# Kernel tuning notes

Measured on AMD Instinct MI355X. Metric: run time of the kernel, lower is better.

## Reference

```python
"""Two layers of a bidirectional hybrid encoder trunk with Hymba-style parallel head groups.

Inputs:
  x               (BATCH, SEQ, D_MODEL) float32 residual stream
  meta_tokens     (N_META, D_MODEL) learned meta tokens prepended before layer 0
  rel_bias_table  (N_BUCKETS, A_HEADS) T5 relative-position bias, shared by all layers
  per-layer parameters stacked on a leading DEPTH axis
Output:
  (BATCH, SEQ, D_MODEL): final RMSNorm of the residual stream, meta positions dropped.

Each layer: h += W_out [ RMSNorm_a(A(u)) * silu(g_a) || RMSNorm_b(B(u)) * silu(g_b) ],  u = RMSNorm(h)
  A = windowed GQA (+-128 tokens, meta tokens always visible, per-head sink logit, T5 bias)
  B = multi-head latent attention (low-rank q / kv latents, decoupled rotary key), dense bidirectional
"""
import math
import jax, jax.numpy as jnp
from jax import lax
import numpy as np

D_MODEL = 1024
BATCH = 16
SEQ = 2048
DEPTH = 2

N_META = 16
BLOCK = 128
WINDOW = 128
A_HEADS = 8
A_KV_HEADS = 2
A_HEAD_DIM = 64
A_WIDTH = A_HEADS * A_HEAD_DIM
B_HEADS = 8
B_NOPE_DIM = 64
B_ROPE_DIM = 32
B_V_DIM = 64
B_WIDTH = B_HEADS * B_V_DIM
Q_LORA_RANK = 256
KV_LORA_RANK = 128
MIX_WIDTH = A_WIDTH + B_WIDTH
IN_SIZES = (A_WIDTH, A_KV_HEADS * A_HEAD_DIM, A_KV_HEADS * A_HEAD_DIM, A_WIDTH,
            Q_LORA_RANK, KV_LORA_RANK, B_ROPE_DIM, B_WIDTH)
IN_WIDTH = 2 * A_WIDTH + 2 * A_KV_HEADS * A_HEAD_DIM + Q_LORA_RANK + KV_LORA_RANK + B_ROPE_DIM + B_WIDTH
N_BUCKETS = 32
MAX_DISTANCE = 128
ROPE_THETA = 10000.0
EPS = 1e-6


def rms_norm(x, g):
    xf = x.astype(jnp.float32)
    y = xf * lax.rsqrt(jnp.mean(xf * xf, axis=-1, keepdims=True) + EPS)
    return (y * g.astype(jnp.float32)).astype(x.dtype)


def t5_bucket(rel):
    """Bidirectional T5 bucket of rel = key_pos - query_pos (int32)."""
    nb = N_BUCKETS // 2
    max_exact = nb // 2
    ret = jnp.where(rel > 0, nb, 0)
    n = jnp.abs(rel)
    nf = jnp.maximum(n, 1).astype(jnp.float32)
    large = max_exact + (jnp.log(nf / max_exact) / math.log(MAX_DISTANCE / max_exact)
                         * (nb - max_exact)).astype(jnp.int32)
    large = jnp.minimum(large, nb - 1)
    return ret + jnp.where(n < max_exact, n, large)


def rel_bias(table, q_pos, k_pos):
    """q_pos (..., Q), k_pos (..., K) -> bias (..., H, Q, K) float32."""
    b = t5_bucket(k_pos[..., None, :] - q_pos[..., :, None])
    return jnp.moveaxis(table.astype(jnp.float32)[b], -1, -3)


def softmax_with_sink(logits, sink, mask):
    """logits (..., H, Q, K) f32; sink (H,) extra per-head logit absorbing probability mass."""
    logits = jnp.where(mask, logits, -jnp.inf)
    s = sink.astype(jnp.float32)[:, None, None]
    m = jnp.maximum(jnp.max(logits, axis=-1, keepdims=True), s)
    e = jnp.exp(logits - m)
    return e / (jnp.sum(e, axis=-1, keepdims=True) + jnp.exp(s - m))


def apply_rope(x, cos, sin):
    x1, x2 = jnp.split(x.astype(jnp.float32), 2, axis=-1)
    return jnp.concatenate([x1 * cos - x2 * sin, x2 * cos + x1 * sin], axis=-1).astype(x.dtype)


def window_attention(q, k, v, sink, table):
    """q (B, L, A_HEADS, dh); k, v (B, L, A_KV_HEADS, dh); L = N_META + S. Returns (B, L, A_WIDTH)."""
    B, L = q.shape[0], q.shape[1]
    S = L - N_META
    nb = S // BLOCK
    g = A_HEADS // A_KV_HEADS
    dh = A_HEAD_DIM
    scale = dh ** -0.5
    q = q.reshape(B, L, A_KV_HEADS, g, dh)
    qm, qr = q[:, :N_META], q[:, N_META:]
    km, kr = k[:, :N_META], k[:, N_META:]
    vm, vr = v[:, :N_META], v[:, N_META:]

    qb = qr.reshape(B, nb, BLOCK, A_KV_HEADS, g, dh)
    pad = ((0, 0), (BLOCK, BLOCK), (0, 0), (0, 0))

    def band(t, tm):
        tp = jnp.pad(t, pad).reshape(B, nb + 2, BLOCK, A_KV_HEADS, dh)
        tb = jnp.concatenate([tp[:, :-2], tp[:, 1:-1], tp[:, 2:]], axis=2)
        tmb = jnp.broadcast_to(tm[:, None], (B, nb, N_META, A_KV_HEADS, dh))
        return jnp.concatenate([tmb, tb], axis=2)

    kb, vb = band(kr, km), band(vr, vm)
    blk = jnp.arange(nb)[:, None]
    q_idx = blk * BLOCK + jnp.arange(BLOCK)[None, :]
    k_idx = (blk - 1) * BLOCK + jnp.arange(3 * BLOCK)[None, :]
    valid = ((k_idx[:, None, :] >= 0) & (k_idx[:, None, :] < S)
             & (jnp.abs(q_idx[:, :, None] - k_idx[:, None, :]) <= WINDOW))
    mask = jnp.concatenate([jnp.ones((nb, BLOCK, N_META), bool), valid], axis=-1)
    q_pos = N_META + q_idx
    k_pos = jnp.concatenate([jnp.broadcast_to(jnp.arange(N_META)[None], (nb, N_META)), N_META + k_idx], axis=-1)
    bias = rel_bias(table, q_pos, k_pos)
    logits = jnp.einsum('bnqhgd,bnkhd->bnhgqk', qb, kb).astype(jnp.float32) * scale
    logits = logits.reshape(B, nb, A_HEADS, BLOCK, N_META + 3 * BLOCK) + bias[None]
    p = softmax_with_sink(logits, sink, mask[None, :, None]).astype(v.dtype)
    p = p.reshape(B, nb, A_KV_HEADS, g, BLOCK, N_META + 3 * BLOCK)
    out_r = jnp.einsum('bnhgqk,bnkhd->bnqhgd', p, vb).reshape(B, S, A_WIDTH)

    km2 = jnp.concatenate([km, kr[:, :BLOCK]], axis=1)
    vm2 = jnp.concatenate([vm, vr[:, :BLOCK]], axis=1)
    qp = jnp.arange(N_META)
    kp = jnp.arange(N_META + BLOCK)
    mmask = jnp.abs(kp[None, :] - qp[:, None]) <= WINDOW
    mbias = rel_bias(table, qp, kp)
    ml = jnp.einsum('bqhgd,bkhd->bhgqk', qm, km2).astype(jnp.float32) * scale
    ml = ml.reshape(B, A_HEADS, N_META, N_META + BLOCK) + mbias[None]
    mp = softmax_with_sink(ml, sink, mmask).astype(v.dtype).reshape(B, A_KV_HEADS, g, N_META, N_META + BLOCK)
    out_m = jnp.einsum('bhgqk,bkhd->bqhgd', mp, vm2).reshape(B, N_META, A_WIDTH)
    return jnp.concatenate([out_m, out_r], axis=1)


def mla_attention(q_nope, q_rope, k_nope, k_rope, v):
    """q_nope/k_nope (B,L,H,64), q_rope (B,L,H,32), k_rope (B,L,32) shared by heads, v (B,L,H,64).
    Dense bidirectional attention swept over 128-query blocks. Returns (B, L, B_WIDTH)."""
    B, L = q_nope.shape[0], q_nope.shape[1]
    S = L - N_META
    nb = S // BLOCK
    scale = (B_NOPE_DIM + B_ROPE_DIM) ** -0.5

    def attend(qn, qr):
        logits = (jnp.einsum('bqhd,bkhd->bhqk', qn, k_nope)
                  + jnp.einsum('bqhd,bkd->bhqk', qr, k_rope)).astype(jnp.float32) * scale
        p = jax.nn.softmax(logits, axis=-1).astype(v.dtype)
        return jnp.einsum('bhqk,bkhd->bqhd', p, v)

    out_m = attend(q_nope[:, :N_META], q_rope[:, :N_META]).reshape(B, N_META, B_WIDTH)
    qn_b = jnp.moveaxis(q_nope[:, N_META:].reshape(B, nb, BLOCK, B_HEADS, B_NOPE_DIM), 1, 0)
    qr_b = jnp.moveaxis(q_rope[:, N_META:].reshape(B, nb, BLOCK, B_HEADS, B_ROPE_DIM), 1, 0)
    out_r = lax.map(lambda a: attend(a[0], a[1]), (qn_b, qr_b))
    out_r = jnp.moveaxis(out_r, 0, 1).reshape(B, S, B_WIDTH)
    return jnp.concatenate([out_m, out_r], axis=1)


def hybrid_layer(h, norm_in, w_in, sink_a, norm_q_lat, w_uq, norm_kv_lat, w_ukv,
                 norm_out_a, norm_out_b, w_out, rel_table, cos, sin):
    B, L = h.shape[0], h.shape[1]
    u = rms_norm(h, norm_in)
    proj = jnp.einsum('bld,de->ble', u, w_in)
    offsets = np.cumsum(IN_SIZES)[:-1].tolist()
    qa, ka, va, ga, cq, ckv, kr, gb = jnp.split(proj, offsets, axis=-1)

    ya = window_attention(qa.reshape(B, L, A_HEADS, A_HEAD_DIM),
                          ka.reshape(B, L, A_KV_HEADS, A_HEAD_DIM),
                          va.reshape(B, L, A_KV_HEADS, A_HEAD_DIM), sink_a, rel_table)

    q = jnp.einsum('blr,re->ble', rms_norm(cq, norm_q_lat), w_uq).reshape(B, L, B_HEADS, B_NOPE_DIM + B_ROPE_DIM)
    q_nope, q_rope = q[..., :B_NOPE_DIM], q[..., B_NOPE_DIM:]
    q_rope = apply_rope(q_rope, cos[:, None], sin[:, None])
    kv = jnp.einsum('blr,re->ble', rms_norm(ckv, norm_kv_lat), w_ukv).reshape(B, L, B_HEADS, B_NOPE_DIM + B_V_DIM)
    k_nope, vb = kv[..., :B_NOPE_DIM], kv[..., B_NOPE_DIM:]
    k_rope = apply_rope(kr, cos, sin)
    yb = mla_attention(q_nope, q_rope, k_nope, k_rope, vb)

    y = jnp.concatenate([rms_norm(ya, norm_out_a) * jax.nn.silu(ga),
                         rms_norm(yb, norm_out_b) * jax.nn.silu(gb)], axis=-1)
    return h + jnp.einsum('ble,ed->bld', y, w_out)


def setup_inputs(seed: int = 0) -> dict:
    key = jax.random.key(seed)
    ks = jax.random.split(key, 16)
    f32 = jnp.float32
    nrm = lambda k, s, sc: jax.random.normal(k, s, f32) * sc
    gain = lambda k, s: 1.0 + 0.1 * jax.random.normal(k, s, f32)
    return {
        "x": nrm(ks[0], (BATCH, SEQ, D_MODEL), 1.0),
        "meta_tokens": nrm(ks[1], (N_META, D_MODEL), 1.0),
        "rel_bias_table": nrm(ks[2], (N_BUCKETS, A_HEADS), 0.5),
        "norm_in": gain(ks[3], (DEPTH, D_MODEL)),
        "w_in": nrm(ks[4], (DEPTH, D_MODEL, IN_WIDTH), D_MODEL ** -0.5),
        "sink_a": nrm(ks[5], (DEPTH, A_HEADS), 0.5),
        "norm_q_lat": gain(ks[6], (DEPTH, Q_LORA_RANK)),
        "w_uq": nrm(ks[7], (DEPTH, Q_LORA_RANK, B_HEADS * (B_NOPE_DIM + B_ROPE_DIM)), Q_LORA_RANK ** -0.5),
        "norm_kv_lat": gain(ks[8], (DEPTH, KV_LORA_RANK)),
        "w_ukv": nrm(ks[9], (DEPTH, KV_LORA_RANK, B_HEADS * (B_NOPE_DIM + B_V_DIM)), KV_LORA_RANK ** -0.5),
        "norm_out_a": gain(ks[10], (DEPTH, A_WIDTH)),
        "norm_out_b": gain(ks[11], (DEPTH, B_WIDTH)),
        "w_out": nrm(ks[12], (DEPTH, MIX_WIDTH, D_MODEL), MIX_WIDTH ** -0.5),
        "norm_final": gain(ks[13], (D_MODEL,)),
    }


def reference(x, meta_tokens, rel_bias_table, norm_in, w_in, sink_a, norm_q_lat, w_uq,
              norm_kv_lat, w_ukv, norm_out_a, norm_out_b, w_out, norm_final):
    B = x.shape[0]
    meta = jnp.broadcast_to(meta_tokens.astype(x.dtype)[None], (B, N_META, D_MODEL))
    h = jnp.concatenate([meta, x], axis=1)
    L = h.shape[1]
    half = B_ROPE_DIM // 2
    freqs = ROPE_THETA ** (-jnp.arange(half, dtype=jnp.float32) / half)
    ang = jnp.arange(L, dtype=jnp.float32)[:, None] * freqs[None, :]
    cos, sin = jnp.cos(ang), jnp.sin(ang)
    for i in range(DEPTH):
        h = hybrid_layer(h, norm_in[i], w_in[i], sink_a[i], norm_q_lat[i], w_uq[i], norm_kv_lat[i],
                         w_ukv[i], norm_out_a[i], norm_out_b[i], w_out[i], rel_bias_table, cos, sin)
    return rms_norm(h[:, N_META:], norm_final)
```

## Files before the change

kernel.hip:

```cpp
#include <hip/hip_runtime.h>
#include <hip/hip_cooperative_groups.h>
#include <cstdio>
#include <cstdint>
namespace cg = cooperative_groups;

#ifndef PROBE_REP
#define PROBE_REP 0
#endif
#ifndef PROBE_ABL
#define PROBE_ABL 0
#endif
#ifndef USE_CG_SYNC
#define USE_CG_SYNC 0
#endif
constexpr int DM = 1024, NBATCH = 16, SEQ = 2048, NMETA = 16, LTOK = SEQ + NMETA, MROWS = NBATCH * LTOK;
constexpr int MPAD = MROWS + 256;
constexpr int INW = 2208, N1 = 2304;
constexpr int NTHREADS = 512;
constexpr float EPS = 1e-6f;
constexpr float LOG2E = 1.4426950408889634f;
constexpr float QA_SCALE = 0.125f * LOG2E;
constexpr float QB_SCALE = 0.10206207261596577f * LOG2E;
constexpr int BIASW = 4128;

typedef unsigned short bf16_t;
typedef float nt_f4 __attribute__((ext_vector_type(4)));
typedef unsigned int u32;

__device__ __forceinline__ float bf2f(bf16_t v) { return __uint_as_float(((u32)v) << 16); }
__device__ __forceinline__ bf16_t f2bf(float f) { u32 u = __float_as_uint(f); u = (u + 0x7fffu + ((u >> 16) & 1u)) >> 16; return (bf16_t)u; }

constexpr size_t al256(size_t x) { return (x + 255) & ~(size_t)255; }
constexpr size_t OFF_CTL = 0;
constexpr size_t CTL_BYTES = 32768;
constexpr size_t OFF_COS = CTL_BYTES;
constexpr size_t OFF_SIN = OFF_COS + al256((size_t)LTOK * 16 * 4);
constexpr size_t OFF_BIAS = OFF_SIN + al256((size_t)LTOK * 16 * 4);
constexpr size_t OFF_A2T = OFF_BIAS + al256((size_t)8 * BIASW * 4);
constexpr size_t OFF_SSQH = OFF_A2T + al256((size_t)2 * 2560 * 4);
constexpr size_t OFF_SSQY = OFF_SSQH + al256((size_t)16 * MROWS * 4);
constexpr size_t OFF_SSQC = OFF_SSQY + al256((size_t)32 * MROWS * 4);
constexpr size_t OFF_W1T = OFF_SSQC + al256((size_t)8 * MROWS * 4);
constexpr size_t OFF_W2QT = OFF_W1T + al256((size_t)2 * N1 * 1024 * 2);
constexpr size_t OFF_W3T = OFF_W2QT + al256((size_t)2 * 1792 * 256 * 2);
constexpr size_t OFF_H = OFF_W3T + al256((size_t)2 * 1024 * 1024 * 2);
constexpr size_t OFF_QA = OFF_H + al256((size_t)MPAD * 1024 * 2);
constexpr size_t OFF_KA = OFF_QA + al256((size_t)MPAD * 512 * 2);
constexpr size_t OFF_VA = OFF_KA + al256((size_t)MPAD * 128 * 2);
constexpr size_t OFF_GAS = OFF_VA + al256((size_t)MPAD * 128 * 2);
constexpr size_t OFF_GBS = OFF_GAS + al256((size_t)MPAD * 512 * 2);
constexpr size_t OFF_CQ = OFF_GBS + al256((size_t)MPAD * 512 * 2);
constexpr size_t OFF_QBN = OFF_CQ + al256((size_t)MPAD * 512 * 2);
constexpr size_t OFF_QBR = OFF_QBN + al256((size_t)MPAD * 512 * 2);
constexpr size_t OFF_KNB = OFF_QBR + al256((size_t)MPAD * 256 * 2);
constexpr size_t OFF_VB = OFF_KNB + al256((size_t)MPAD * 512 * 2);
constexpr size_t OFF_Y = OFF_VB + al256((size_t)MPAD * 512 * 2);
constexpr size_t WS_END = OFF_Y + al256((size_t)MPAD * 1024 * 2);

struct Params {
    const float* x; const float* meta; const float* relb; const float* norm_in; const float* w_in; const float* sink; const float* norm_q; const float* w_uq;
    const float* norm_kv; const float* w_ukv; const float* norm_oa; const float* norm_ob; const float* w_out; const float* norm_f;
    float* out; unsigned char* ws;
};

struct Bufs {
    unsigned char* ws;
#define BUF_F(name, off) __device__ __forceinline__ float* name() const { return (float*)(ws + (off)); }
#define BUF_H(name, off) __device__ __forceinline__ bf16_t* name() const { return (bf16_t*)(ws + (off)); }
    BUF_F(cosT, OFF_COS) BUF_F(sinT, OFF_SIN) BUF_F(bias, OFF_BIAS) BUF_F(ssqh, OFF_SSQH) BUF_F(ssqy, OFF_SSQY) BUF_F(ssqc, OFF_SSQC)
    BUF_H(w1t, OFF_W1T) BUF_H(w2, OFF_W2QT) BUF_H(w3t, OFF_W3T) BUF_H(H, OFF_H) BUF_H(QA, OFF_QA) BUF_H(KA, OFF_KA) BUF_H(VA, OFF_VA)
    BUF_H(GAS, OFF_GAS) BUF_H(GBS, OFF_GBS) BUF_H(CQX, OFF_CQ) BUF_H(QBN, OFF_QBN) BUF_H(QBR, OFF_QBR) BUF_H(KNB, OFF_KNB) BUF_H(VB, OFF_VB) BUF_H(Y, OFF_Y)
#undef BUF_F
#undef BUF_H
};
__device__ __forceinline__ Bufs make_bufs(unsigned char* ws) { Bufs b; b.ws = ws; return b; }

__device__ __forceinline__ float wave_sum(float v) {
#pragma unroll
    for (int o = 1; o < 64; o <<= 1) v += __shfl_xor(v, o);
    return v;
}
__device__ __forceinline__ int t5_bucket(int rel) {
    const int ret = rel > 0 ? 16 : 0; const int n = rel < 0 ? -rel : rel;
    int b;
    if (n < 8) b = n;
    else b = n >= 91 ? 15 : n >= 64 ? 14 : n >= 46 ? 13 : n >= 32 ? 12 : n >= 23 ? 11 : n >= 16 ? 10 : n >= 12 ? 9 : 8;
    return ret + b;
}

__device__ __forceinline__ void transpose_item(const float* W, int ldw, const float* gain, int k0, int kvalid, int srcbase, bool perm, bool zero, bf16_t* WT, int Kd, int n0, float* scr, int lane) {
#pragma unroll 4
    for (int i = 0; i < 32; ++i) {
        const int kk = 2 * i + (lane >> 5), c = lane & 31, k = k0 + kk;
        float v = 0.f;
        if (!zero && k < kvalid) { const int sc = srcbase + (perm ? ((c >> 1) + 16 * (c & 1)) : c); v = W[(size_t)k * ldw + sc]; if (gain) v *= gain[k]; }
        scr[kk * 33 + c] = v;
    }
    __builtin_amdgcn_s_waitcnt(0xc07f); asm volatile("" ::: "memory");
    const int c8 = lane & 7;
#pragma unroll
    for (int j = 0; j < 4; ++j) {
        const int n = (lane >> 3) + 8 * j; const float* s = scr + (8 * c8) * 33 + n;
        uint4 o;
        o.x = (u32)f2bf(s[0 * 33]) | ((u32)f2bf(s[1 * 33]) << 16); o.y = (u32)f2bf(s[2 * 33]) | ((u32)f2bf(s[3 * 33]) << 16);
        o.z = (u32)f2bf(s[4 * 33]) | ((u32)f2bf(s[5 * 33]) << 16); o.w = (u32)f2bf(s[6 * 33]) | ((u32)f2bf(s[7 * 33]) << 16);
        *(uint4*)(WT + (size_t)(n0 + n) * Kd + k0 + 8 * c8) = o;
    }
    __builtin_amdgcn_s_waitcnt(0xc07f); asm volatile("" ::: "memory");
}

__device__ __forceinline__ void phase_prologue(const Params& p, const Bufs& B, float* lds) {
    const int tid = threadIdx.x, lane = tid & 63, wave = tid >> 6;
    const int gw = blockIdx.x * 8 + wave, NGW = gridDim.x * 8;
    float* scr = lds + wave * (64 * 33);
    constexpr int I1 = 16 * 72;
    constexpr int I2 = 4 * 24;
    constexpr int I3 = 4 * 32;
    constexpr int I4 = 16 * 32;
    constexpr int IL = I1 + I2 + I3 + I4;
    for (int it = gw; it < 2 * IL; it += NGW) {
        const int l = it / IL; int r = it % IL;
        if (r < I1) {
            const int kb = r / 72, nb = r % 72, n0 = nb * 32;
            int srcbase = 0; bool perm = false, zero = false;
            if (n0 < 1280) srcbase = n0;
            else if (n0 < 1792) srcbase = 1696 + (n0 - 1280);
            else if (n0 < 2048) srcbase = 1280 + (n0 - 1792);
            else { const int j = n0 - 2048; if (j < 128) srcbase = 1536 + j; else if (j < 160) { srcbase = 1664; perm = true; } else zero = true; }
            transpose_item(p.w_in + (size_t)l * 1024 * INW, INW, p.norm_in + l * 1024, kb * 64, 1024, srcbase, perm, zero, B.w1t() + (size_t)l * N1 * 1024, 1024, n0, scr, lane);
            continue;
        }
        r -= I1;
        if (r < I2) {
            const int kb = r / 24, nb = r % 24, n0 = nb * 32;
            int srcbase; bool perm = false;
            if (n0 < 512) { const int h = n0 / 64, d0 = n0 % 64; srcbase = 96 * h + d0; }
            else { const int h = (n0 - 512) / 32; srcbase = 96 * h + 64; perm = true; }
            transpose_item(p.w_uq + (size_t)l * 256 * 768, 768, p.norm_q + l * 256, kb * 64, 256, srcbase, perm, false, B.w2() + (size_t)l * 1792 * 256, 256, n0, scr, lane);
            continue;
        }
        r -= I2;
        if (r < I3) {
            const int kb = r / 32, nb = r % 32, n0 = nb * 32;
            int srcbase;
            if (n0 < 512) { const int h = n0 / 64, d0 = n0 % 64; srcbase = 128 * h + d0; }
            else { const int j = n0 - 512, h = j / 64, d0 = j % 64; srcbase = 128 * h + 64 + d0; }
            transpose_item(p.w_ukv + (size_t)l * 128 * 1024, 1024, p.norm_kv + l * 128, kb * 64, 128, srcbase, false, false, B.w2() + (size_t)l * 1792 * 256 + (size_t)768 * 256, 256, n0, scr, lane);
            continue;
        }
        r -= I3;
        {
            const int kb = r / 32, nb = r % 32, n0 = nb * 32;
            transpose_item(p.w_out + (size_t)l * 1024 * 1024, 1024, nullptr, kb * 64, 1024, n0, false, false, B.w3t() + (size_t)l * 1024 * 1024, 1024, n0, scr, lane);
        }
    }
    for (int r0 = gw * 4; r0 < MROWS; r0 += NGW * 4) {
        float4 v[4][4];
#pragma unroll
        for (int q = 0; q < 4; ++q) {
            const int r = r0 + q, b = r / LTOK, pp = r % LTOK;
            const float* src = pp < NMETA ? p.meta + (size_t)pp * DM : p.x + ((size_t)b * SEQ + (pp - NMETA)) * DM;
#pragma unroll
            for (int j = 0; j < 4; ++j) { const nt_f4 t_ = __builtin_nontemporal_load((const nt_f4*)(src + j * 256 + lane * 4)); v[q][j] = make_float4(t_.x, t_.y, t_.z, t_.w); }
        }
#pragma unroll
        for (int q = 0; q < 4; ++q) {
            const int r = r0 + q; float s = 0.f;
#pragma unroll
            for (int j = 0; j < 4; ++j) {
                const float4 w = v[q][j];
                s += w.x * w.x + w.y * w.y + w.z * w.z + w.w * w.w;
                uint2 o; o.x = (u32)f2bf(w.x) | ((u32)f2bf(w.y) << 16); o.y = (u32)f2bf(w.z) | ((u32)f2bf(w.w) << 16);
                *(uint2*)(B.H() + (size_t)r * DM + j * 256 + lane * 4) = o;
            }
            s = wave_sum(s);
            if (lane < 16) B.ssqh()[(size_t)lane * MROWS + r] = lane == 0 ? s : 0.f;
        }
    }
    const int gt = blockIdx.x * NTHREADS + tid, NGT = gridDim.x * NTHREADS;
    if (gt < 1024) ((unsigned*)(p.ws + OFF_CTL))[gt] = 0u;
    for (int i = gt; i < 64 * 512 / 8; i += NGT) ((uint4*)(B.VB() + (size_t)MROWS * 512))[i] = make_uint4(0u, 0u, 0u, 0u);
    for (int i = gt; i < LTOK * 16; i += NGT) {
        const int pos = i >> 4, j = i & 15;
        const float freq = exp2f(-(float)j * (13.287712379549449f / 16.0f));
        const float ang = (float)pos * freq;
        B.cosT()[i] = cosf(ang); B.sinT()[i] = sinf(ang);
    }
    for (int i = gt; i < 8 * BIASW; i += NGT) {
        const int h = i / BIASW, rel = (i % BIASW) - LTOK;
        B.bias()[i] = p.relb[t5_bucket(rel) * 8 + h] * LOG2E;
    }
    for (int i = gt; i < 2 * 2560; i += NGT) {
        const int g = i / 2560, t = (i % 2560) / 1280, j = i % 1280, hq = j / 320, rel = (j % 320) - 160;
        const float bv = p.relb[t5_bucket(rel) * 8 + 4 * g + hq] * LOG2E;
        ((float*)(B.ws + OFF_A2T))[i] = (t == 0 && (rel < -128 || rel > 128)) ? -INFINITY : bv;
    }
}

__device__ __forceinline__ float row_rs16(const float* part, int r, float inv_n) {
    float s = 0.f;
#pragma unroll
    for (int i = 0; i < 16; ++i) s += part[(size_t)i * MROWS + r];
    return rsqrtf(s * inv_n + EPS);
}


namespace pg8 {
#define PG8_LAS __attribute__((address_space(3)))
typedef short bf16x8 __attribute__((ext_vector_type(8)));
typedef float f32x4 __attribute__((ext_vector_type(4)));
typedef unsigned u32x4 __attribute__((ext_vector_type(4)));
constexpr int BM = 256, BK = 64, HALF = 128, HTB = HALF * BK * 2, STAGE_BYTES = 8 * HTB, NXCD = 8, WGM = 8;
constexpr int XTRA_OFF = STAGE_BYTES;
constexpr int MAXU = 6;

__device__ __forceinline__ int lds_byte(int r, int c) { const int st = (r >> 4) * 2 + (c >> 5), rr = r & 15, cc = c & 31, ob = rr * 64 + cc * 2; return st * 1024 + (ob ^ (((ob >> 9) & 1) << 5)); }
__device__ __forceinline__ void stage_rc(int b, int& R, int& C) { const int st = b / 1024, sb = b % 1024, swz = sb ^ (((sb >> 9) & 1) << 5); R = (st >> 1) * 16 + swz / 64; C = (st & 1) * 32 + (swz % 64) / 2; }
__device__ __forceinline__ int perm32(int rho) { const int n = rho >> 4, i = rho & 15; return 8 * (i >> 2) + 4 * n + (i & 3); }

struct Unit { int pm, pn; };
struct Gemm { const bf16_t* A; const bf16_t* Bt; int M, N, K; int lda = 0  ; int asplit = 1 << 30, aoffc = 0  , k2 = 0  ; };
struct StaticOrder {
    int nM, nN, nwg, G, c;
    __device__ void init(int M, int N, int G_, int c_) { nM = M / BM; nN = N / BM; nwg = nM * nN; G = G_; c = c_; }
    __device__ bool next(int i, Unit& u) const {
        const long L = (long)i * G + c; if (L >= nwg) return false;
        int wgid = (int)L; { const int q = nwg / NXCD, r = nwg % NXCD, xcd = wgid % NXCD, off = wgid / NXCD; wgid = (xcd < r ? xcd * (q + 1) : r * (q + 1) + (xcd - r) * q) + off; }
        const int nig = WGM * nN, gid = wgid / nig, fm = gid * WGM, gsz = (nM - fm) < WGM ? (nM - fm) : WGM;
        u.pm = fm + ((wgid % nig) % gsz); u.pn = (wgid % nig) / gsz; return true;
    }
};
__device__ __forceinline__ unsigned cvt_pk_bf16(float lo, float hi) { unsigned r; asm volatile("v_cvt_pk_bf16_f32 %0, %1, %2" : "=v"(r) : "v"(lo), "v"(hi)); return r; }

template <class Epi>
__device__ __forceinline__ void gemm_phase(PG8_LAS unsigned char* lds, const Gemm g, const StaticOrder& S, const Epi& E) {
    int tid_ = threadIdx.x; asm volatile("" : "+v"(tid_));
    const int tid = tid_, wid = __builtin_amdgcn_readfirstlane(tid >> 6), lane = tid & 63, wr = wid >> 2, wc = wid & 3, fr = lane & 15, fq = lane >> 4;
    const int K = g.K, nt = K / BK, lda = g.lda ? g.lda : g.K;
    unsigned voffA[2], voffB[2];
#pragma unroll
    for (int i = 0; i < 2; ++i) { int R, C; stage_rc(tid * 16 + i * 8192, R, C); const int Rb = Epi::PERM ? ((R & ~31) + perm32(R & 31)) : R;
        voffA[i] = (unsigned)(R * lda + C) * 2u; voffB[i] = (unsigned)(Rb * K + C) * 2u; }
    const size_t kstep = (size_t)(BK * 2);
    const size_t hstep = (size_t)HALF * K * 2, hstepA = (size_t)HALF * lda * 2;
    const size_t tstep = 2 * hstep, tstepA = 2 * hstepA;
#define PG8_ABASE(u) ((const char*)g.A + (size_t)(u).pm * tstepA + ((u).pn >= g.asplit ? (size_t)g.aoffc * 2 : (size_t)0))
    const unsigned ldsw = (unsigned)wid * 1024u;
    const int aoff = lds_byte(wr * 64 + fr, fq * 8), boff = lds_byte(wc * 32 + fr, fq * 8);
#define PG8_SA(b, h) (((b) * 2 + (h)) * HTB)
#define PG8_SB(b, h) ((4 + (b) * 2 + (h)) * HTB)
#define PG8_STAGE(bufoff, gbase, voff) do { _Pragma("unroll") for (int _i = 0; _i < 2; ++_i) \
        __builtin_amdgcn_global_load_lds((const unsigned*)((const char*)(gbase) + (voff)[_i]), (PG8_LAS unsigned*)(lds + (bufoff) + ldsw + _i * 8192), 16, 0, 0); } while (0)
#define PG8_LDA(dst, b, h) do { _Pragma("unroll") for (int m = 0; m < 4; ++m) _Pragma("unroll") for (int k = 0; k < 2; ++k) dst[m][k] = *(const PG8_LAS bf16x8*)(lds + PG8_SA(b, h) + aoff + m * 2048 + k * 1024); } while (0)
#define PG8_LDB(dst, b, h) do { _Pragma("unroll") for (int n = 0; n < 2; ++n) _Pragma("unroll") for (int k = 0; k < 2; ++k) dst[n][k] = *(const PG8_LAS bf16x8*)(lds + PG8_SB(b, h) + boff + n * 2048 + k * 1024); } while (0)
#define PG8_MMA(ai, bj, At, Bt) do { __builtin_amdgcn_s_setprio(1); _Pragma("unroll") for (int m = 0; m < 4; ++m) _Pragma("unroll") for (int n = 0; n < 2; ++n) _Pragma("unroll") for (int k = 0; k < 2; ++k) \
        acc[ai][bj][m][n] = __builtin_amdgcn_mfma_f32_16x16x32_bf16(Bt[n][k], At[m][k], acc[ai][bj][m][n], 0, 0, 0); __builtin_amdgcn_s_setprio(0); } while (0)
#define PG8_WAIT_V(n) asm volatile("s_waitcnt vmcnt(" #n ")" ::: "memory")
#define PG8_WAIT_L(n) asm volatile("s_waitcnt lgkmcnt(" #n ")" ::: "memory")
#define PG8_BAR __builtin_amdgcn_s_barrier()
#define PG8_SCHED __builtin_amdgcn_sched_barrier(0)
    Unit cur, nxt; int ui = 0;
    if (!S.next(0, cur)) return;
    f32x4 acc[2][2][4][2];
#pragma unroll
    for (int a = 0; a < 2; ++a)
#pragma unroll
        for (int b = 0; b < 2; ++b)
#pragma unroll
            for (int m = 0; m < 4; ++m)
#pragma unroll
                for (int n = 0; n < 2; ++n) acc[a][b][m][n] = (f32x4){0.f, 0.f, 0.f, 0.f};
    bf16x8 At[4][2], B0[2][2], B1[2][2];
    const char* cA = PG8_ABASE(cur); const char* cB = (const char*)g.Bt + (size_t)cur.pn * tstep;
    PG8_STAGE(PG8_SB(0, 0), cB, voffB); PG8_STAGE(PG8_SB(0, 1), cB + hstep, voffB); PG8_STAGE(PG8_SA(0, 0), cA, voffA); PG8_STAGE(PG8_SA(0, 1), cA + hstepA, voffA);
    if (wr == 1) PG8_BAR;
    PG8_WAIT_V(2); PG8_BAR;
    PG8_STAGE(PG8_SB(1, 0), cB + kstep, voffB); PG8_STAGE(PG8_SA(1, 0), cA + kstep, voffA); PG8_STAGE(PG8_SB(1, 1), cB + hstep + kstep, voffB);
    PG8_WAIT_V(6); PG8_BAR;
    for (;;) {
        const bool has_next = S.next(ui + 1, nxt);
        const char* nA = has_next ? PG8_ABASE(nxt) : cA; const char* nB = has_next ? (const char*)g.Bt + (size_t)nxt.pn * tstep : cB;
        PG8_LAS const float* xs = (PG8_LAS const float*)(lds + XTRA_OFF) + ui * 512;
        const int ntu = (g.k2 && cur.pn >= g.asplit) ? g.k2 / BK : nt;
#pragma unroll 1
        for (int t = 0; t < ntu; t += 2) {
            const bool last = (t == ntu - 2);
            const char* a1 = cA + (size_t)(t + 1) * kstep;
            const char* a2 = last ? nA : cA + (size_t)(t + 2) * kstep; const char* b2 = last ? nB : cB + (size_t)(t + 2) * kstep;
            const char* a3 = a2 + kstep; const char* b3 = b2 + kstep;
            if constexpr (Epi::HAS_MID) { if (t == (ntu >> 1)) E.mid(acc, wr, fr, xs); }
            PG8_LDB(B0, 0, 0); PG8_LDB(B1, 0, 1); PG8_SCHED; PG8_LDA(At, 0, 0); PG8_STAGE(PG8_SA(1, 1), a1 + hstepA, voffA);
            PG8_WAIT_V(8); PG8_WAIT_L(0); PG8_BAR; PG8_MMA(0, 0, At, B0); PG8_MMA(0, 1, At, B1); PG8_BAR; PG8_SCHED;
            PG8_LDA(At, 0, 1); PG8_STAGE(PG8_SB(0, 0), b2, voffB); PG8_STAGE(PG8_SB(0, 1), b2 + hstep, voffB); PG8_STAGE(PG8_SA(0, 0), a2, voffA);
            PG8_WAIT_V(8); PG8_WAIT_L(0); PG8_BAR; PG8_MMA(1, 0, At, B0); PG8_MMA(1, 1, At, B1); PG8_BAR; PG8_SCHED;
            PG8_LDB(B0, 1, 0); PG8_LDB(B1, 1, 1); PG8_SCHED; PG8_LDA(At, 1, 0); PG8_STAGE(PG8_SA(0, 1), a2 + hstepA, voffA);
            PG8_WAIT_V(8); PG8_WAIT_L(0); PG8_BAR; PG8_MMA(0, 0, At, B0); PG8_MMA(0, 1, At, B1); PG8_BAR; PG8_SCHED;
            PG8_LDA(At, 1, 1); PG8_STAGE(PG8_SB(1, 0), b3, voffB); PG8_STAGE(PG8_SB(1, 1), b3 + hstep, voffB); PG8_STAGE(PG8_SA(1, 0), a3, voffA);
            PG8_WAIT_V(8); PG8_WAIT_L(0); PG8_BAR; PG8_MMA(1, 0, At, B0); PG8_MMA(1, 1, At, B1); PG8_BAR; PG8_SCHED;
        }
        if (wr == 0) PG8_BAR;
        E(acc, cur, wr, wc, fr, fq, xs);
        if (!has_next) break;
#pragma unroll
        for (int a = 0; a < 2; ++a)
#pragma unroll
            for (int b = 0; b < 2; ++b)
#pragma unroll
                for (int m = 0; m < 4; ++m)
#pragma unroll
                    for (int n = 0; n < 2; ++n) acc[a][b][m][n] = (f32x4){0.f, 0.f, 0.f, 0.f};
        cur = nxt; cA = nA; cB = nB; ++ui;
        if (wr == 1) PG8_BAR;
    }
    PG8_WAIT_V(0);
    PG8_BAR;
#undef PG8_ABASE
#undef PG8_SA
#undef PG8_SB
#undef PG8_STAGE
#undef PG8_LDA
#undef PG8_LDB
#undef PG8_MMA
#undef PG8_WAIT_V
#undef PG8_WAIT_L
#undef PG8_BAR
#undef PG8_SCHED
}

template <class F>
__device__ __forceinline__ void fill_row_scalars(PG8_LAS unsigned char* lds, const StaticOrder& S, const F& f) {
    PG8_LAS float* xs = (PG8_LAS float*)(lds + XTRA_OFF);
    Unit u; const int row = threadIdx.x & 255, j = threadIdx.x >> 8;
    for (int i = 0; i < MAXU && S.next(i, u); ++i) xs[i * 512 + j * 256 + row] = f(j, u.pm * BM + row);
    __syncthreads();
}
}

__device__ __forceinline__ float fast_silu(float v) { return v * __builtin_amdgcn_rcpf(1.0f + __builtin_amdgcn_exp2f(-v * LOG2E)); }

__device__ __forceinline__ size_t qfrag_idx(size_t r, int h, int d, int nks, int sh = 0) {
    const int b = (int)(r / LTOK), P = (int)(r - (size_t)b * LTOK) + sh;
    return (((((size_t)(b * 65 + (P >> 5)) * 8 + h) * nks + (d >> 4)) * 2 + ((d >> 3) & 1)) * 32 + (P & 31)) * 8;
}
constexpr int QB_SHIFT = 16;
__device__ __forceinline__ size_t qfrag_blk(int b, int blk, int h, int ks, int hi, int nks) { return ((((size_t)(b * 65 + blk) * 8 + h) * nks + ks) * 2 + hi) * 256; }

struct EpiInProj {
    static constexpr bool PERM = true, HAS_MID = false;
    Bufs B; const float* goa; const float* gob;
    template <int KIND>
    __device__ __forceinline__ void tile(const pg8::f32x4 (&acc)[2][2][4][2], const pg8::Unit& u, int wr, int wc, int fr, int fq, PG8_LAS const float* xs) const {
        using pg8::f32x4; using pg8::u32x4; using pg8::cvt_pk_bf16;
        const int pn = u.pn, cl = wc * 32 + 8 * fq;
        const int rl0 = wr * 64 + fr; const size_t r0 = (size_t)u.pm * 256 + rl0;
        bf16_t* d0; bf16_t* d1; int ld;
        const float* gg = nullptr;
        if (KIND == 0) { ld = 512; d0 = B.QA() + r0 * 512 + pn * 256 + cl; d1 = d0 + 128; }
        else if (KIND == 1) { ld = 128; d0 = B.KA() + r0 * 128 + cl; d1 = B.VA() + r0 * 128 + cl; }
        else if (KIND == 2) { ld = 512; const int c = ((pn - 3) & 1) * 256 + cl; gg = (pn < 5 ? goa : gob) + c; d0 = (pn < 5 ? B.GAS() : B.GBS()) + r0 * 512 + c; d1 = d0 + 128; }
        else if (KIND == 3) { ld = 512; d0 = B.CQX() + r0 * 512 + cl; d1 = d0 + 128; }
        else { ld = 512; d0 = B.CQX() + r0 * 512 + 256 + cl; d1 = d0 + 128; }
        f32x4 g[2][2];
        if (KIND == 2) { g[0][0] = *(const f32x4*)gg; g[0][1] = *(const f32x4*)(gg + 4); g[1][0] = *(const f32x4*)(gg + 128); g[1][1] = *(const f32x4*)(gg + 132); }
#pragma unroll
        for (int ai = 0; ai < 2; ++ai)
#pragma unroll
            for (int m = 0; m < 4; ++m) {
                const int ro = ai * 128 + m * 16; const float rs = xs[rl0 + ro];
                float ssq = 0.f;
#pragma unroll
                for (int bj = 0; bj < 2; ++bj) {
                    f32x4 v0 = acc[ai][bj][m][0] * rs, v1 = acc[ai][bj][m][1] * rs;
                    if (KIND == 0) { v0 = v0 * QA_SCALE; v1 = v1 * QA_SCALE; }
                    if (KIND == 2) {
                        const float rsn = rs * -LOG2E;
                        const f32x4 t0 = acc[ai][bj][m][0] * rsn, t1 = acc[ai][bj][m][1] * rsn;
                        f32x4 e0, e1;
#pragma unroll
                        for (int j = 0; j < 4; ++j) { e0[j] = __builtin_amdgcn_exp2f(t0[j]); e1[j] = __builtin_amdgcn_exp2f(t1[j]); }
                        e0 = e0 + 1.0f; e1 = e1 + 1.0f;
                        f32x4 s0, s1;
#pragma unroll
                        for (int j = 0; j < 4; ++j) { s0[j] = __builtin_amdgcn_rcpf(e0[j]); s1[j] = __builtin_amdgcn_rcpf(e1[j]); }
                        v0 = (v0 * g[bj][0]) * s0; v1 = (v1 * g[bj][1]) * s1;
                    }
                    if (KIND == 3 || (KIND == 4 && bj == 0))
                        ssq += (v0[0] * v0[0] + v0[1] * v0[1]) + (v0[2] * v0[2] + v0[3] * v0[3]) + (v1[0] * v1[0] + v1[1] * v1[1]) + (v1[2] * v1[2] + v1[3] * v1[3]);
                    if (KIND == 4 && bj == 1) {
                        if (wc == 0) {
                            const int pos = (int)((r0 + ro) % LTOK);
                            const f32x4 cs = *(const f32x4*)(B.cosT() + pos * 16 + 4 * fq), sn = *(const f32x4*)(B.sinT() + pos * 16 + 4 * fq);
                            const f32x4 a0 = v0, a1 = v1;
                            v0[0] = a0[0] * cs[0] - a0[1] * sn[0]; v0[1] = a0[1] * cs[0] + a0[0] * sn[0]; v0[2] = a0[2] * cs[1] - a0[3] * sn[1]; v0[3] = a0[3] * cs[1] + a0[2] * sn[1];
                            v1[0] = a1[0] * cs[2] - a1[1] * sn[2]; v1[1] = a1[1] * cs[2] + a1[0] * sn[2]; v1[2] = a1[2] * cs[3] - a1[3] * sn[3]; v1[3] = a1[3] * cs[3] + a1[2] * sn[3];
                        }
                    }
                    u32x4 w; w.x = cvt_pk_bf16(v0[0], v0[1]); w.y = cvt_pk_bf16(v0[2], v0[3]); w.z = cvt_pk_bf16(v1[0], v1[1]); w.w = cvt_pk_bf16(v1[2], v1[3]);
                    if (KIND == 0) { const int c = pn * 256 + bj * 128 + cl; *(u32x4*)(B.QA() + qfrag_idx(r0 + ro, c >> 6, c & 63, 4)) = w; }
                    else *(u32x4*)((bj == 0 ? d0 : d1) + (size_t)ro * ld) = w;
                }
                if (KIND >= 3) {
                    ssq += __shfl_xor(ssq, 16); ssq += __shfl_xor(ssq, 32);
                    if (fq == 0) B.ssqc()[(size_t)((KIND - 3) * 4 + wc) * MROWS + r0 + ro] = ssq;
                }
                asm volatile("" ::: "memory");
            }
    }
    __device__ __forceinline__ void operator()(const pg8::f32x4 (&acc)[2][2][4][2], const pg8::Unit& u, int wr, int wc, int fr, int fq, PG8_LAS const float* xs) const {
        const int pn = u.pn;
        if (pn < 2) tile<0>(acc, u, wr, wc, fr, fq, xs);
        else if (pn == 2) tile<1>(acc, u, wr, wc, fr, fq, xs);
        else if (pn < 7) tile<2>(acc, u, wr, wc, fr, fq, xs);
        else if (pn == 7) tile<3>(acc, u, wr, wc, fr, fq, xs);
        else tile<4>(acc, u, wr, wc, fr, fq, xs);
    }
};
struct RowScalarH { const float* ssqh; __device__ __forceinline__ float operator()(int j, int r) const { return j == 0 ? row_rs16(ssqh, r, 1.0f / 1024.0f) : 0.f; } };

__device__ __forceinline__ void phase_inproj(PG8_LAS unsigned char* lds, const Params& p, const Bufs& B, int l) {
    pg8::Gemm g{B.H(), B.w1t() + (size_t)l * N1 * 1024, MROWS, N1, 1024}; pg8::StaticOrder S; S.init(MROWS, N1, gridDim.x, blockIdx.x);
    pg8::fill_row_scalars(lds, S, RowScalarH{B.ssqh()});
    EpiInProj E{B, p.norm_oa + l * 512, p.norm_ob + l * 512};
    pg8::gemm_phase(lds, g, S, E);
}

__device__ __forceinline__ float rs_c(const float* ssqc, int base, int r, float inv_n) {
    const float s = ssqc[(size_t)(base + 0) * MROWS + r] + ssqc[(size_t)(base + 1) * MROWS + r] + ssqc[(size_t)(base + 2) * MROWS + r] + ssqc[(size_t)(base + 3) * MROWS + r];
    return rsqrtf(s * inv_n + EPS);
}

struct EpiUp {
    static constexpr bool PERM = true, HAS_MID = false;
    Bufs B;
    template <int WHICH>
    __device__ __forceinline__ void tile(const pg8::f32x4 (&acc)[2][2][4][2], const pg8::Unit& u, int pn, int wr, int wc, int fr, int fq, PG8_LAS const float* xs) const {
        using pg8::f32x4; using pg8::u32x4; using pg8::cvt_pk_bf16;
        const int cl = wc * 32 + 8 * fq;
        const int rl0 = wr * 64 + fr; const size_t r0 = (size_t)u.pm * 256 + rl0;
        const bool rope = (WHICH == 0 && pn == 2);
        bf16_t* d0; int ld;
        if (WHICH == 0) { if (pn < 2) { ld = 512; d0 = B.QBN() + r0 * 512 + pn * 256 + cl; } else { ld = 256; d0 = B.QBR() + r0 * 256 + cl; } }
        else { ld = 512; d0 = (pn < 2 ? B.KNB() : B.VB()) + r0 * 512 + (pn & 1) * 256 + cl; }
        const float sc = (WHICH == 0) ? QB_SCALE : 1.0f;
#pragma unroll
        for (int ai = 0; ai < 2; ++ai)
#pragma unroll
            for (int m = 0; m < 4; ++m) {
                const int ro = ai * 128 + m * 16; const float rs = xs[WHICH * 256 + rl0 + ro] * sc;
                f32x4 cs, sn;
                if (rope) { const int pos = (int)((r0 + ro) % LTOK); cs = *(const f32x4*)(B.cosT() + pos * 16 + 4 * fq); sn = *(const f32x4*)(B.sinT() + pos * 16 + 4 * fq); }
#pragma unroll
                for (int bj = 0; bj < 2; ++bj) {
                    f32x4 v0 = acc[ai][bj][m][0] * rs, v1 = acc[ai][bj][m][1] * rs;
                    if (rope) {
                        const f32x4 a0 = v0, a1 = v1;
                        v0[0] = a0[0] * cs[0] - a0[1] * sn[0]; v0[1] = a0[1] * cs[0] + a0[0] * sn[0]; v0[2] = a0[2] * cs[1] - a0[3] * sn[1]; v0[3] = a0[3] * cs[1] + a0[2] * sn[1];
                        v1[0] = a1[0] * cs[2] - a1[1] * sn[2]; v1[1] = a1[1] * cs[2] + a1[0] * sn[2]; v1[2] = a1[2] * cs[3] - a1[3] * sn[3]; v1[3] = a1[3] * cs[3] + a1[2] * sn[3];
                    }
                    u32x4 w; w.x = cvt_pk_bf16(v0[0], v0[1]); w.y = cvt_pk_bf16(v0[2], v0[3]); w.z = cvt_pk_bf16(v1[0], v1[1]); w.w = cvt_pk_bf16(v1[2], v1[3]);
                    if (WHICH == 0) { const int c = (pn < 2 ? pn * 256 : 0) + bj * 128 + cl;
                        if (pn < 2) *(u32x4*)(B.QBN() + qfrag_idx(r0 + ro, c >> 6, c & 63, 4, QB_SHIFT)) = w; else *(u32x4*)(B.QBR() + qfrag_idx(r0 + ro, c >> 5, c & 31, 2, QB_SHIFT)) = w; }
                    else *(u32x4*)(d0 + bj * 128 + (size_t)ro * ld) = w;
                }
                asm volatile("" ::: "memory");
            }
    }
    __device__ __forceinline__ void operator()(const pg8::f32x4 (&acc)[2][2][4][2], const pg8::Unit& u, int wr, int wc, int fr, int fq, PG8_LAS const float* xs) const {
        if (u.pn < 3) tile<0>(acc, u, u.pn, wr, wc, fr, fq, xs); else tile<1>(acc, u, u.pn - 3, wr, wc, fr, fq, xs);
    }
};
struct RowScalarC { const float* ssqc; __device__ __forceinline__ float operator()(int j, int r) const { return j == 0 ? rs_c(ssqc, 0, r, 1.0f / 256.0f) : rs_c(ssqc, 4, r, 1.0f / 128.0f); } };
__device__ __forceinline__ void phase_upproj(PG8_LAS unsigned char* lds, const Bufs& B, int l) {
    pg8::Gemm g{B.CQX(), B.w2() + (size_t)l * 1792 * 256, MROWS, 1792, 256, 512, 3, 256, 128}; pg8::StaticOrder S; S.init(MROWS, 1792, gridDim.x, blockIdx.x);
    pg8::fill_row_scalars(lds, S, RowScalarC{B.ssqc()});
    EpiUp E{B}; pg8::gemm_phase(lds, g, S, E);
}

struct EpiOut {
    static constexpr bool PERM = true, HAS_MID = true;
    bf16_t* H; float* ssqh;
    __device__ __forceinline__ void mid(pg8::f32x4 (&acc)[2][2][4][2], int wr, int fr, PG8_LAS const float* xs) const {
#pragma unroll
        for (int ai = 0; ai < 2; ++ai)
#pragma unroll
            for (int m = 0; m < 4; ++m) { const float f = xs[ai * 128 + wr * 64 + m * 16 + fr];
#pragma unroll
                for (int bj = 0; bj < 2; ++bj)
#pragma unroll
                    for (int n = 0; n < 2; ++n) acc[ai][bj][m][n] = acc[ai][bj][m][n] * f; }
    }
    __device__ __forceinline__ void operator()(const pg8::f32x4 (&acc)[2][2][4][2], const pg8::Unit& u, int wr, int wc, int fr, int fq, PG8_LAS const float* xs) const {
        using pg8::f32x4; using pg8::u32x4; using pg8::cvt_pk_bf16;
        const int pn = u.pn, cl = wc * 32 + 8 * fq;
        const int rl0 = wr * 64 + fr; const size_t r0 = (size_t)u.pm * 256 + rl0;
        bf16_t* d0 = H + r0 * DM + pn * 256 + cl;
#pragma unroll
        for (int ai = 0; ai < 2; ++ai) {
            u32x4 hv[4][2];
#pragma unroll
            for (int m = 0; m < 4; ++m)
#pragma unroll
                for (int bj = 0; bj < 2; ++bj) hv[m][bj] = *(const u32x4*)(d0 + bj * 128 + (size_t)(ai * 128 + m * 16) * DM);
#pragma unroll
            for (int m = 0; m < 4; ++m) {
                const int ro = ai * 128 + m * 16; const float rb = xs[256 + rl0 + ro];
                float ssq = 0.f;
#pragma unroll
                for (int bj = 0; bj < 2; ++bj) {
                    bf16_t* dp = d0 + bj * 128 + (size_t)ro * DM;
                    const u32x4 h4 = hv[m][bj];
                    f32x4 v0 = acc[ai][bj][m][0] * rb, v1 = acc[ai][bj][m][1] * rb;
                    v0[0] += __uint_as_float(h4.x << 16); v0[1] += __uint_as_float(h4.x & 0xffff0000u); v0[2] += __uint_as_float(h4.y << 16); v0[3] += __uint_as_float(h4.y & 0xffff0000u);
                    v1[0] += __uint_as_float(h4.z << 16); v1[1] += __uint_as_float(h4.z & 0xffff0000u); v1[2] += __uint_as_float(h4.w << 16); v1[3] += __uint_as_float(h4.w & 0xffff0000u);
                    ssq += (v0[0] * v0[0] + v0[1] * v0[1]) + (v0[2] * v0[2] + v0[3] * v0[3]) + (v1[0] * v1[0] + v1[1] * v1[1]) + (v1[2] * v1[2] + v1[3] * v1[3]);
                    u32x4 w; w.x = cvt_pk_bf16(v0[0], v0[1]); w.y = cvt_pk_bf16(v0[2], v0[3]); w.z = cvt_pk_bf16(v1[0], v1[1]); w.w = cvt_pk_bf16(v1[2], v1[3]);
                    *(u32x4*)dp = w;
                }
                ssq += __shfl_xor(ssq, 16); ssq += __shfl_xor(ssq, 32);
                if (fq == 0) ssqh[(size_t)(pn * 4 + wc) * MROWS + r0 + ro] = ssq;
            }
            asm volatile("" ::: "memory");
        }
    }
};
struct RowScalarY {
    const float* ssqy;
    __device__ __forceinline__ float operator()(int j, int r) const {
        float sa = 0.f, sb = 0.f;
#pragma unroll
        for (int i = 0; i < 8; ++i) { sa += ssqy[(size_t)i * MROWS + r]; sb += ssqy[(size_t)(8 + i) * MROWS + r]; }
        const float ra = rsqrtf(sa * (1.0f / 512.0f) + EPS), rb = rsqrtf(sb * (1.0f / 512.0f) + EPS);
        return j == 0 ? ra / rb : rb;
    }
};
__device__ __forceinline__ void outproj_tail(PG8_LAS unsigned char* lds, const Bufs& B, int l) {
    typedef short bf16x8 __attribute__((ext_vector_type(8))); typedef float f32x4 __attribute__((ext_vector_type(4)));
    for (int c = blockIdx.x; c < 256; c += gridDim.x) {
        int tid_ = threadIdx.x; asm volatile("" : "+v"(tid_));
        const int tid = tid_, lane = tid & 63, wid = __builtin_amdgcn_readfirstlane(tid >> 6);
        const int rg = c >> 4, cg = c & 15, r0 = (MROWS - 256) + 16 * rg, n0 = 64 * cg;
        PG8_LAS float* part = (PG8_LAS float*)lds;
        PG8_LAS float* rsc = part + 8 * 1024;
        if (tid < 32) {
            const int row = tid & 15, j = tid >> 4; float sa = 0.f;
#pragma unroll
            for (int i = 0; i < 8; ++i) sa += B.ssqy()[(size_t)(8 * j + i) * MROWS + r0 + row];
            rsc[j * 16 + row] = rsqrtf(sa * (1.0f / 512.0f) + EPS);
        }
        const int fr = lane & 15, kq = lane >> 4;
        f32x4 acc[4];
#pragma unroll
        for (int cb = 0; cb < 4; ++cb) acc[cb] = (f32x4){0.f, 0.f, 0.f, 0.f};
        const bf16_t* Ap = B.Y() + (size_t)(r0 + fr) * 1024 + wid * 128 + kq * 8;
        const bf16_t* Bp = B.w3t() + (size_t)l * 1024 * 1024 + (size_t)(n0 + fr) * 1024 + wid * 128 + kq * 8;
#pragma unroll
        for (int ks = 0; ks < 4; ++ks) {
            const bf16x8 a = *(const bf16x8*)(Ap + ks * 32);
#pragma unroll
            for (int cb = 0; cb < 4; ++cb) { const bf16x8 bb = *(const bf16x8*)(Bp + (size_t)cb * 16 * 1024 + ks * 32); acc[cb] = __builtin_amdgcn_mfma_f32_16x16x32_bf16(a, bb, acc[cb], 0, 0, 0); }
        }
        __syncthreads();
#pragma unroll
        for (int i = 0; i < 4; ++i) { const int row = 4 * kq + i; const float sc = rsc[(wid >> 2) * 16 + row];
#pragma unroll
            for (int cb = 0; cb < 4; ++cb) part[wid * 1024 + row * 64 + cb * 16 + fr] = acc[cb][i] * sc; }
        __syncthreads();
        const int row = tid >> 5, cp = tid & 31;
        float s0 = 0.f, s1 = 0.f;
#pragma unroll
        for (int w = 0; w < 8; ++w) { s0 += part[w * 1024 + row * 64 + 2 * cp]; s1 += part[w * 1024 + row * 64 + 2 * cp + 1]; }
        unsigned* hp = (unsigned*)(B.H() + (size_t)(r0 + row) * DM + n0 + 2 * cp);
        const unsigned hv = *hp;
        const float v0 = __uint_as_float(hv << 16) + s0, v1 = __uint_as_float(hv & 0xffff0000u) + s1;
        *hp = pg8::cvt_pk_bf16(v0, v1);
        float ss = v0 * v0 + v1 * v1;
#pragma unroll
        for (int o = 1; o < 32; o <<= 1) ss += __shfl_xor(ss, o);
        if (cp == 0) B.ssqh()[(size_t)cg * MROWS + r0 + row] = ss;
        __syncthreads();
    }
}
__device__ __forceinline__ void phase_outproj(PG8_LAS unsigned char* lds, const Bufs& B, int l) {
    outproj_tail(lds, B, l);
    pg8::Gemm g{B.Y(), B.w3t() + (size_t)l * 1024 * 1024, MROWS - 256, 1024, 1024}; pg8::StaticOrder S; S.init(MROWS - 256, 1024, gridDim.x, blockIdx.x);
    pg8::fill_row_scalars(lds, S, RowScalarY{B.ssqy()});
    EpiOut E{B.H(), B.ssqh()}; pg8::gemm_phase(lds, g, S, E);
}

namespace att {
#define ATT_LAS __attribute__((address_space(3)))
typedef short bf16x8 __attribute__((ext_vector_type(8)));
typedef float f32x16 __attribute__((ext_vector_type(16)));
typedef short s16x4 __attribute__((ext_vector_type(4)));
typedef short v4i16_t __attribute__((ext_vector_type(4)));
typedef unsigned u32x4 __attribute__((ext_vector_type(4)));
constexpr int KBUF = 0, KTILE_MAX = 64 * 208, VBUF = 2 * KTILE_MAX, WSF = VBUF + 2 * 8192, OST = WSF + 2048, BIASL = OST + 8 * 4096, LDS_END = BIASL + BIASW * 4, UWORD = 147456 - 128;
constexpr float THR = 8.0f;
constexpr int NUNITS = 1024 + 544 + 128;
__device__ __forceinline__ int crow(int r, int hi) { return (r & 3) + 8 * (r >> 2) + 4 * hi; }
typedef float f32x2_t __attribute__((ext_vector_type(2))); typedef __bf16 bf16x2_t __attribute__((ext_vector_type(2)));
__device__ __forceinline__ unsigned cvtpk(float lo, float hi) { f32x2_t v = {lo, hi}; bf16x2_t b = __builtin_convertvector(v, bf16x2_t); return __builtin_bit_cast(unsigned, b); }
__device__ __forceinline__ s16x4 vtr(ATT_LAS const unsigned char* p) { return __builtin_bit_cast(s16x4, __builtin_amdgcn_ds_read_tr16_b64_v4i16((ATT_LAS v4i16_t*)p)); }

template <int TYPE, bool NORMALIZED = false>
__device__ __forceinline__ void attn_store(const Bufs& B, const f32x16& o0, const f32x16& o1, float lsum, int b, int h, int Pw, ATT_LAS unsigned char* lds, int wid, int lane, int wsf_off = WSF, int ost_off = OST, bool dummy = false) {
    const int r32 = lane & 31, hi = lane >> 5; const size_t rb = (size_t)b * LTOK;
    ATT_LAS float* wsf = (ATT_LAS float*)(lds + wsf_off) + wid * 64;
    if (!NORMALIZED) { lsum += __shfl_xor(lsum, 32); if (hi == 0) wsf[32 + r32] = lsum; }
    ATT_LAS bf16_t* stg = (ATT_LAS bf16_t*)(lds + ost_off + wid * 4096);
#pragma unroll
    for (int r = 0; r < 16; ++r) {
        const int qr = crow(r, hi); const float rinv = NORMALIZED ? 1.0f : __builtin_amdgcn_rcpf(wsf[32 + qr]);
        stg[qr * 64 + r32] = f2bf(o0[r] * rinv); stg[qr * 64 + 32 + r32] = f2bf(o1[r] * rinv);
    }
    const bf16_t* G = (TYPE == 0 ? B.GAS() : B.GBS());
    const int ch = lane & 7;
#pragma unroll
    for (int i = 0; i < 4; ++i) {
        const int row = i * 8 + (lane >> 3), Pr = Pw + row;
        const u32x4 ov = *(ATT_LAS const u32x4*)(stg + row * 64 + ch * 8);
        const bool ok = Pr < LTOK; const size_t grow = rb + (ok ? Pr : LTOK - 1);
        const u32x4 gv = *(const u32x4*)(G + grow * 512 + h * 64 + ch * 8);
        const unsigned ou[4] = {ov.x, ov.y, ov.z, ov.w}, gu[4] = {gv.x, gv.y, gv.z, gv.w}; unsigned yw[4]; float ss = 0.f;
#pragma unroll
        for (int j = 0; j < 4; ++j) {
            const float a0 = __uint_as_float(ou[j] << 16), a1 = __uint_as_float(ou[j] & 0xffff0000u);
            ss += a0 * a0 + a1 * a1;
            yw[j] = cvtpk(a0 * __uint_as_float(gu[j] << 16), a1 * __uint_as_float(gu[j] & 0xffff0000u));
        }
        ss += __shfl_xor(ss, 1); ss += __shfl_xor(ss, 2); ss += __shfl_xor(ss, 4);
        if (ok) {
            bf16_t* Yb = dummy ? (bf16_t*)(B.ws + WS_END) : B.Y(); float* sq = dummy ? (float*)(B.ws + WS_END + (size_t)MPAD * 2048) : B.ssqy();
            *(u32x4*)(Yb + grow * 1024 + TYPE * 512 + h * 64 + ch * 8) = (u32x4){yw[0], yw[1], yw[2], yw[3]};
            if (ch == 0) sq[(size_t)(TYPE * 8 + h) * MROWS + grow] = ss;
        }
    }
}

constexpr int B_KSLOT = 64 * 208, B_NSK = 4, B_NSV = 4, B_KRING = 0, B_VRING = B_NSK * B_KSLOT, B_DUMP = B_VRING + B_NSV * 8192, B_WSF = B_DUMP + 8192, B_OST = B_WSF + 2048, B_END = B_OST + 8 * 4096;
static_assert(B_END <= 143360, "B unit LDS map");
__device__ __forceinline__ int imin(int a, int b) { return a < b ? a : b; }
__device__ __forceinline__ void glds16(const void* gsrc, unsigned lds_dst) { unsigned keep;
    asm volatile("s_mov_b32 %0, m0\n\ts_mov_b32 m0, %2\n\ts_nop 0\n\tglobal_load_lds_dwordx4 %1, off\n\ts_mov_b32 m0, %0" : "=&s"(keep) : "v"(gsrc), "s"(lds_dst) : "memory"); }
typedef unsigned u32x2 __attribute__((ext_vector_type(2)));
__device__ __forceinline__ u32x2 gload8(const void* p) { u32x2 r; asm volatile("global_load_dwordx2 %0, %1, off" : "=v"(r) : "v"(p) : "memory"); return r; }
__device__ __forceinline__ unsigned atom_add_untracked(unsigned* p, unsigned v) { unsigned r; asm volatile("global_atomic_add %0, %1, %2, off sc0" : "=v"(r) : "v"(p), "v"(v) : "memory"); return r; }
__device__ __forceinline__ u32x4 gload16(const void* p) { u32x4 r; asm volatile("global_load_dwordx4 %0, %1, off" : "=v"(r) : "v"(p) : "memory"); return r; }
__device__ __forceinline__ float max3f(float a, float b, float c) { float r; asm("v_max3_f32 %0, %1, %2, %3" : "=v"(r) : "v"(a), "v"(b), "v"(c)); return r; }
__device__ __forceinline__ float rowmax32(const f32x16& p0, const f32x16& p1) {
    float a = max3f(p0[0], p0[1], p1[0]), b = max3f(p0[2], p0[3], p1[1]); a = max3f(a, p1[2], p1[3]);
#pragma unroll
    for (int r = 4; r < 16; r += 4) { a = max3f(a, p0[r], p0[r + 1]); b = max3f(b, p0[r + 2], p0[r + 3]); a = max3f(a, p1[r], p1[r + 1]); b = max3f(b, p1[r + 2], p1[r + 3]); }
    float m = fmaxf(a, b);
    return fmaxf(m, __shfl_xor(m, 32));
}
template <int ABL, bool HASNEXT = false>
__device__ __forceinline__ void attn_unit_b(const Bufs& B, int b, int h, int qt, ATT_LAS unsigned char* lds, unsigned* ctr, volatile ATT_LAS unsigned* uw, bool pf, bool pre = false) {
    constexpr int NKS = 6, KROWB = 208, NT = 33;
    int tid_ = threadIdx.x; asm volatile("" : "+v"(tid_));
    const int tid = tid_, lane = tid & 63, r32 = lane & 31, hi = lane >> 5, wid = __builtin_amdgcn_readfirstlane(tid >> 6);
    const int Pw = (qt < 8 ? 16 + 256 * qt : -16) + 32 * wid, P = Pw + r32, Pc = P < 0 ? 0 : (P < LTOK ? P : LTOK - 1);
    const bool wave_valid = (ABL == 6) ? false : (qt < 8 || wid == 0);
    const size_t rb = (size_t)b * LTOK, rowq = rb + Pc;
    const unsigned lds0 = (unsigned)(uintptr_t)lds;
#define B_SRC(LN_, WD_, RB_, HH_, K1_, K2_, V1_) do { \
        const int c1 = 64 * (WD_) + (LN_), kkey1 = c1 / 13, kcol1 = c1 % 13; \
        const int c2 = 64 * ((WD_) + 8) + (LN_), kkey2 = (c2 / 13) & 63, kcol2 = c2 % 13;          \
        const int vkey = 8 * (WD_) + ((LN_) >> 3), vcs = ((LN_) & 7) ^ (((vkey >> 1) & 1) << 2); \
        const bf16_t* knb = B.KNB() + (RB_) * 512 + (HH_) * 64; const bf16_t* ckr = B.CQX() + (RB_) * 512 + 256 + 128; \
        K1_ = kcol1 < 8 ? (const char*)(knb + (size_t)kkey1 * 512 + kcol1 * 8) : (const char*)(ckr + (size_t)kkey1 * 512 + ((kcol1 - 8) & 3) * 8); \
        const char* ks2 = kcol2 < 8 ? (const char*)(knb + (size_t)kkey2 * 512 + kcol2 * 8) : (const char*)(ckr + (size_t)kkey2 * 512 + ((kcol2 - 8) & 3) * 8); \
        K2_ = (WD_) < 5 ? ks2 : K1_;                           \
        V1_ = (const char*)(B.VB() + (RB_) * 512 + (HH_) * 64 + vcs * 8 + (size_t)vkey * 512); \
    } while (0)
    const char* ks1; const char* ks2x; const char* vs1;
    B_SRC(lane, wid, rb, h, ks1, ks2x, vs1);
#define B_GLDS(src, off) glds16((src), (unsigned)__builtin_amdgcn_readfirstlane((int)(lds0 + (unsigned)(off))))
#define DMA_K1(kt) B_GLDS(ks1 + (size_t)(kt) * 65536u, B_KRING + ((kt) % B_NSK) * B_KSLOT + wid * 1024)
#define DMA_K2(kt) B_GLDS(ks2x + (size_t)(kt) * 65536u, wid < 5 ? B_KRING + ((kt) % B_NSK) * B_KSLOT + (wid + 8) * 1024 : B_DUMP + wid * 1024)
#define DMA_V(kt)  B_GLDS(vs1 + (size_t)(kt) * 65536u, B_VRING + ((kt) % B_NSV) * 8192 + wid * 1024)
#define B_WAITBAR(N) do { asm volatile("s_waitcnt vmcnt(" #N ") lgkmcnt(0)" ::: "memory"); __builtin_amdgcn_s_barrier(); asm volatile("" ::: "memory"); } while (0)
    if (!pre) { DMA_K1(0); DMA_K2(0); DMA_V(0); DMA_K1(1); DMA_K2(1); DMA_V(1); DMA_K1(2); DMA_K2(2); }
    bf16x8 qf[NKS];
#pragma unroll
    for (int ks = 0; ks < NKS; ++ks) {
        const int blk = (Pw + QB_SHIFT) >> 5;
        const bf16_t* qp = (ks < 4) ? B.QBN() + qfrag_blk(b, blk, h, ks, hi, 4) + r32 * 8 : B.QBR() + qfrag_blk(b, blk, h, ks - 4, hi, 2) + r32 * 8;
        qf[ks] = *(const bf16x8*)qp;
    }
    asm volatile("" : "+v"(qf[0]), "+v"(qf[1]), "+v"(qf[2]), "+v"(qf[3]), "+v"(qf[4]), "+v"(qf[5]));
    const int q4 = (lane & 15) >> 2, p4 = lane & 3, g1 = (lane >> 4) & 1, swz = (q4 >> 1) & 1;
    const int vrd0 = (4 * hi + q4) * 128 + 32 * g1 + 8 * p4 + 64 * swz, vrd1 = (4 * hi + q4) * 128 + 32 * g1 + 8 * p4 + 64 * (1 - swz);
    const int krd = r32 * KROWB + hi * 16;
    ATT_LAS float* wsf = (ATT_LAS float*)(lds + B_WSF) + wid * 64;
    B_WAITBAR(6);
    float mhat = 0.f;
    f32x16 o0, o1, c0, c1v, lacc, negm;
#pragma unroll
    for (int r = 0; r < 16; ++r) { o0[r] = 0.f; o1[r] = 0.f; c0[r] = 0.f; c1v[r] = 0.f; lacc[r] = 0.f; negm[r] = 0.f; }
    const bf16x8 ones = (bf16x8){0x3f80, 0x3f80, 0x3f80, 0x3f80, 0x3f80, 0x3f80, 0x3f80, 0x3f80};
    if (wave_valid) {
        ATT_LAS const unsigned char* kb_ = lds + B_KRING + krd;
#pragma unroll
        for (int ks = 0; ks < NKS; ++ks) {
            const bf16x8 k0_ = *(ATT_LAS const bf16x8*)(kb_ + ks * 32), k1_ = *(ATT_LAS const bf16x8*)(kb_ + 32 * KROWB + ks * 32);
            c0 = __builtin_amdgcn_mfma_f32_32x32x16_bf16(k0_, qf[ks], c0, 0, 0, 0); c1v = __builtin_amdgcn_mfma_f32_32x32x16_bf16(k1_, qf[ks], c1v, 0, 0, 0);
        }
        asm volatile("s_nop 15\n\ts_nop 7" : "+v"(c0), "+v"(c1v));
        const float tmax = rowmax32(c0, c1v);
        mhat = tmax;
#pragma unroll
        for (int r = 0; r < 16; ++r) { c0[r] -= mhat; c1v[r] -= mhat; negm[r] = -mhat; }
    }
    asm volatile("" : "+v"(negm));
    B_WAITBAR(0);
#define SB() __builtin_amdgcn_sched_barrier(0)
#define EXP2(x) x = __builtin_amdgcn_exp2f(x)
#define B_KREADH(ks) do { kf[2 * (ks)] = *(ATT_LAS const bf16x8*)(kb_ + (ks) * 32); } while (0)
#define B_KREAD(ks) do { kf[2 * (ks)] = *(ATT_LAS const bf16x8*)(kb_ + (ks) * 32); kf[2 * (ks) + 1] = *(ATT_LAS const bf16x8*)(kb_ + 32 * KROWB + (ks) * 32); } while (0)
#define VRD(i) va[i] = vtr(vb + (((i) & 2) ? vrd1 : vrd0) + ((i) >> 2) * 2048 + ((i) & 1) * 1024)
#define PWG(g, C, base) pw[g] = (u32x4){cvtpk(C[base], C[base + 1]), cvtpk(C[base + 2], C[base + 3]), cvtpk(C[base + 4], C[base + 5]), cvtpk(C[base + 6], C[base + 7])}
#define VF0(ks) (bf16x8){va[4 * (ks)][0], va[4 * (ks)][1], va[4 * (ks)][2], va[4 * (ks)][3], va[4 * (ks) + 1][0], va[4 * (ks) + 1][1], va[4 * (ks) + 1][2], va[4 * (ks) + 1][3]}
#define VF1(ks) (bf16x8){va[4 * (ks) + 2][0], va[4 * (ks) + 2][1], va[4 * (ks) + 2][2], va[4 * (ks) + 2][3], va[4 * (ks) + 3][0], va[4 * (ks) + 3][1], va[4 * (ks) + 3][2], va[4 * (ks) + 3][3]}
#define QK0(ks) n0 = __builtin_amdgcn_mfma_f32_32x32x16_bf16(kf[2 * (ks)], qf[ks], n0, 0, 0, 0)
#define QK1(ks) n1 = __builtin_amdgcn_mfma_f32_32x32x16_bf16(kf[2 * (ks) + 1], qf[ks], n1, 0, 0, 0)
#define PVO0(ks) o0 = __builtin_amdgcn_mfma_f32_32x32x16_bf16(VF0(ks), __builtin_bit_cast(bf16x8, pw[ks]), o0, 0, 0, 0)
#define PVO1(ks) o1 = __builtin_amdgcn_mfma_f32_32x32x16_bf16(VF1(ks), __builtin_bit_cast(bf16x8, pw[ks]), o1, 0, 0, 0)
#define PVL(ks)  lacc = __builtin_amdgcn_mfma_f32_32x32x16_bf16(ones, __builtin_bit_cast(bf16x8, pw[ks]), lacc, 0, 0, 0)
#define MX3(P, lo) a_ = max3f(a_, P[lo], P[lo + 1]); b_ = max3f(b_, P[lo + 2], P[lo + 3])
#define B_ITER(T, QKF, ISSM, MSKF, ENDW, CI0, CI1, CO0, CO1, HQ, LP) do { \
        if (wave_valid) { \
            bf16x8 kf[2 * NKS]; s16x4 va[16]; u32x4 pw[4]; float a_ = 0.f, b_ = 0.f, tmax_ = 0.f; \
            ATT_LAS const unsigned char* kb_ = lds + B_KRING + (((T) + 1) % B_NSK) * B_KSLOT + krd; \
            ATT_LAS const unsigned char* vb = lds + B_VRING + ((T) % B_NSV) * 8192; \
            if (QKF) { if (HQ) { B_KREADH(0); B_KREADH(1); B_KREADH(2); } else { B_KREAD(0); B_KREAD(1); B_KREAD(2); } } \
            VRD(0); VRD(1); VRD(2); VRD(3); \
            EXP2(CI0[0]); EXP2(CI0[1]); EXP2(CI0[2]); EXP2(CI0[3]); EXP2(CI0[4]); EXP2(CI0[5]); EXP2(CI0[6]); EXP2(CI0[7]); PWG(0, CI0, 0); \
            SB(); \
            if (QKF) CO0 = __builtin_amdgcn_mfma_f32_32x32x16_bf16(kf[0], qf[0], negm, 0, 0, 0); \
            if (QKF) { if (HQ) B_KREADH(3); else B_KREAD(3); } if (!(LP)) VRD(4); if (!(LP)) EXP2(CI0[8]); if (!(LP)) EXP2(CI0[9]); SB(); \
            if (QKF && !(HQ)) CO1 = __builtin_amdgcn_mfma_f32_32x32x16_bf16(kf[1], qf[0], negm, 0, 0, 0); \
            if (!(LP)) VRD(5); if (!(LP)) EXP2(CI0[10]); if (!(LP)) EXP2(CI0[11]); SB(); \
            if (QKF) CO0 = __builtin_amdgcn_mfma_f32_32x32x16_bf16(kf[2], qf[1], CO0, 0, 0, 0); \
            if (QKF) { if (HQ) B_KREADH(4); else B_KREAD(4); } if (!(LP)) VRD(6); if (!(LP)) EXP2(CI0[12]); if (!(LP)) EXP2(CI0[13]); SB(); \
            if (QKF && !(HQ)) CO1 = __builtin_amdgcn_mfma_f32_32x32x16_bf16(kf[3], qf[1], CO1, 0, 0, 0); \
            if (!(LP)) VRD(7); if (!(LP)) EXP2(CI0[14]); if (!(LP)) EXP2(CI0[15]); SB(); \
            if (QKF) CO0 = __builtin_amdgcn_mfma_f32_32x32x16_bf16(kf[4], qf[2], CO0, 0, 0, 0); \
            if (QKF) { if (HQ) B_KREADH(5); else B_KREAD(5); } if (!(LP)) VRD(8); if (!(LP)) PWG(1, CI0, 8); SB(); \
            if (QKF && !(HQ)) CO1 = __builtin_amdgcn_mfma_f32_32x32x16_bf16(kf[5], qf[2], CO1, 0, 0, 0); \
            if (!(LP)) VRD(9); if (!(LP)) EXP2(CI1[0]); if (!(LP)) EXP2(CI1[1]); SB(); \
            if (QKF) CO0 = __builtin_amdgcn_mfma_f32_32x32x16_bf16(kf[6], qf[3], CO0, 0, 0, 0); \
            if (!(LP)) VRD(10); if (!(LP)) EXP2(CI1[2]); if (!(LP)) EXP2(CI1[3]); SB(); \
            if (QKF && !(HQ)) CO1 = __builtin_amdgcn_mfma_f32_32x32x16_bf16(kf[7], qf[3], CO1, 0, 0, 0); \
            if (!(LP)) VRD(11); if (!(LP)) EXP2(CI1[4]); if (!(LP)) EXP2(CI1[5]); SB(); \
            if (QKF) CO0 = __builtin_amdgcn_mfma_f32_32x32x16_bf16(kf[8], qf[4], CO0, 0, 0, 0); \
            if (!(LP)) VRD(12); if (!(LP)) EXP2(CI1[6]); if (!(LP)) EXP2(CI1[7]); SB(); \
            if (QKF && !(HQ)) CO1 = __builtin_amdgcn_mfma_f32_32x32x16_bf16(kf[9], qf[4], CO1, 0, 0, 0); \
            if (!(LP)) VRD(13); if (!(LP)) PWG(2, CI1, 0); SB(); \
            if (QKF) CO0 = __builtin_amdgcn_mfma_f32_32x32x16_bf16(kf[10], qf[5], CO0, 0, 0, 0); \
            if (!(LP)) VRD(14); if (!(LP)) EXP2(CI1[8]); if (!(LP)) EXP2(CI1[9]); SB(); \
            if (QKF && !(HQ)) CO1 = __builtin_amdgcn_mfma_f32_32x32x16_bf16(kf[11], qf[5], CO1, 0, 0, 0); \
            if (!(LP)) VRD(15); if (!(LP)) EXP2(CI1[10]); if (!(LP)) EXP2(CI1[11]); SB(); \
            PVO0(0); if (!(LP)) EXP2(CI1[12]); if (!(LP)) EXP2(CI1[13]); SB(); \
            PVO1(0); if (!(LP)) EXP2(CI1[14]); if (!(LP)) EXP2(CI1[15]); SB(); \
            PVL(0);  if (ISSM == 1) DMA_K1((T) + 3); SB(); \
            if (!(LP)) PVO0(1); if (!(LP)) PWG(3, CI1, 8); SB(); \
            if (!(LP)) PVO1(1); if (ISSM == 1) DMA_K2((T) + 3); SB(); \
            if (!(LP)) PVL(1);  if (ISSM >= 1) DMA_V((T) + 2); \
                     if (MSKF) { _Pragma("unroll") for (int r = 0; r < 16; ++r) { if (r >= 8) CO0[r] = -INFINITY; CO1[r] = -INFINITY; } } SB(); \
            if (!(LP)) PVO0(2); if (QKF) { a_ = max3f(CO0[0], CO0[1], CO1[0]); b_ = max3f(CO0[2], CO0[3], CO1[1]); a_ = max3f(a_, CO1[2], CO1[3]); } SB(); \
            if (!(LP)) PVO1(2); if (QKF) { MX3(CO0, 4); MX3(CO1, 4); } SB(); \
            if (!(LP)) PVL(2);  if (QKF) { MX3(CO0, 8); MX3(CO1, 8); } if (ISSM == 1) DMA_K1((T) + 4); SB(); \
            if (!(LP)) PVO0(3); if (QKF) { MX3(CO0, 12); MX3(CO1, 12); } SB(); \
            if (!(LP)) PVO1(3); if (QKF) { tmax_ = fmaxf(a_, b_); tmax_ = fmaxf(tmax_, __shfl_xor(tmax_, 32)); } if (ISSM == 1) DMA_K2((T) + 4); SB(); \
            if (!(LP)) PVL(3);  if (ISSM == 1) DMA_V((T) + 3); SB(); \
            if (QKF) { \
                if (__any(tmax_ > THR)) { \
                    const float dl = fmaxf(tmax_, 0.f), f = __builtin_amdgcn_exp2f(-dl); \
                    mhat += dl; \
                    _Pragma("unroll") for (int r = 0; r < 16; ++r) { CO0[r] -= dl; CO1[r] -= dl; negm[r] = -mhat; } \
                    asm volatile("" : "+v"(negm)); \
                    _Pragma("unroll") for (int r = 0; r < 16; ++r) { o0[r] *= f; o1[r] *= f; lacc[r] *= f; } \
                } \
            } \
        } else { \
            if (ISSM == 1) { DMA_K1((T) + 3); DMA_K2((T) + 3); DMA_V((T) + 2); DMA_K1((T) + 4); DMA_K2((T) + 4); DMA_V((T) + 3); } else if (ISSM == 2) DMA_V((T) + 2); \
        } \
        SB(); \
        ENDW; \
    } while (0)
    unsigned nxt = 0; u32x4 gp[4];
    {
        f32x16 n0, n1;
#pragma unroll
        for (int r = 0; r < 16; ++r) { n0[r] = 0.f; n1[r] = 0.f; }
        static_assert(NT == 33, "tile-loop unrolling below assumes 33 tiles");
#pragma unroll 1
        for (int t = 0; t <= 28; t += 2) { B_ITER(t, true, 1, false, asm volatile("" ::: "memory"), c0, c1v, n0, n1, false, false); B_ITER(t + 1, true, 0, false, B_WAITBAR(0), n0, n1, c0, c1v, false, false); }
        B_ITER(30, true, 2, false, asm volatile("" ::: "memory"), c0, c1v, n0, n1, false, false);
        B_ITER(31, true, 0, true, B_WAITBAR(0), n0, n1, c0, c1v, true, false);
        if (pf && tid == 0) nxt = atom_add_untracked(ctr, 1u);
#pragma unroll
        for (int i = 0; i < 4; ++i) { const int Pg = Pw + i * 8 + (lane >> 3);
            gp[i] = gload16(B.GBS() + (rb + (Pg < 0 ? 0 : (Pg < LTOK ? Pg : LTOK - 1))) * 512 + h * 64 + (lane & 7) * 8); }
        B_ITER(32, false, 0, false, asm volatile("" ::: "memory"), c0, c1v, n0, n1, false, true);
    }
    if (HASNEXT) {
        asm volatile("s_waitcnt lgkmcnt(0)" ::: "memory"); __builtin_amdgcn_s_barrier(); asm volatile("" ::: "memory");
        const char* nk1; const char* nk2; const char* nv1;
        const int nbh = b * 8 + h + 32;
        int ln2 = lane, wd2 = wid; asm volatile("" : "+v"(ln2), "+s"(wd2));
        B_SRC(ln2, wd2, (size_t)(nbh >> 3) * LTOK, (nbh & 7), nk1, nk2, nv1);
#define N_K1(kt) B_GLDS(nk1 + (size_t)(kt) * 65536u, B_KRING + ((kt) % B_NSK) * B_KSLOT + wid * 1024)
#define N_K2(kt) B_GLDS(nk2 + (size_t)(kt) * 65536u, wid < 5 ? B_KRING + ((kt) % B_NSK) * B_KSLOT + (wid + 8) * 1024 : B_DUMP + wid * 1024)
#define N_V(kt)  B_GLDS(nv1 + (size_t)(kt) * 65536u, B_VRING + ((kt) % B_NSV) * 8192 + wid * 1024)
        N_K1(0); N_K2(0); N_V(0); N_K1(1); N_K2(1); N_V(1); N_K1(2); N_K2(2);
#undef N_K1
#undef N_K2
#undef N_V
    }
#undef B_ITER
#undef MX3
#undef SB
#undef EXP2
#undef VRD
#undef PWG
#undef VF0
#undef VF1
#undef QK0
#undef QK1
#undef PVO0
#undef PVO1
#undef PVL
    if (HASNEXT) asm volatile("s_waitcnt vmcnt(8)" : "+v"(nxt), "+v"(gp[0]), "+v"(gp[1]), "+v"(gp[2]), "+v"(gp[3]) :: "memory");
    else asm volatile("s_waitcnt vmcnt(0)" : "+v"(nxt), "+v"(gp[0]), "+v"(gp[1]), "+v"(gp[2]), "+v"(gp[3]) :: "memory");
    if (wave_valid) {
        const float inv = __builtin_amdgcn_rcpf(lacc[0]); float ss = 0.f;
        ATT_LAS unsigned char* stg = lds + B_OST + wid * 4096;
        const int sw = (r32 ^ (r32 >> 3)) & 7;
#pragma unroll
        for (int i = 0; i < 8; ++i) {
            const int k = i & 3;
            const float v0 = (i < 4 ? o0[4 * k] : o1[4 * k]) * inv, v1 = (i < 4 ? o0[4 * k + 1] : o1[4 * k + 1]) * inv, v2 = (i < 4 ? o0[4 * k + 2] : o1[4 * k + 2]) * inv, v3 = (i < 4 ? o0[4 * k + 3] : o1[4 * k + 3]) * inv;
            ss += v0 * v0 + v1 * v1 + v2 * v2 + v3 * v3;
            *(ATT_LAS u32x2*)(stg + r32 * 128 + ((i ^ sw) << 4) + 8 * hi) = (u32x2){cvtpk(v0, v1), cvtpk(v2, v3)};
        }
        ss += __shfl_xor(ss, 32);
        if ((unsigned)P < (unsigned)LTOK && hi == 0) { float* sq = ABL ? (float*)(B.ws + WS_END + (size_t)MPAD * 2048) : B.ssqy(); sq[(size_t)(8 + h) * MROWS + rowq] = ss; }
        bf16_t* Yb = (ABL ? (bf16_t*)(B.ws + WS_END) : B.Y()) + 512 + h * 64 + (lane & 7) * 8;
#pragma unroll
        for (int i = 0; i < 4; ++i) {
            const int row = i * 8 + (lane >> 3), Pr = Pw + row;
            const u32x4 ov = *(ATT_LAS const u32x4*)(stg + row * 128 + (((lane & 7) ^ ((row ^ (row >> 3)) & 7)) << 4));
            const unsigned ou[4] = {ov.x, ov.y, ov.z, ov.w}, gu[4] = {gp[i].x, gp[i].y, gp[i].z, gp[i].w}; unsigned yw[4];
#pragma unroll
            for (int j = 0; j < 4; ++j) yw[j] = cvtpk(__uint_as_float(ou[j] << 16) * __uint_as_float(gu[j] << 16), __uint_as_float(ou[j] & 0xffff0000u) * __uint_as_float(gu[j] & 0xffff0000u));
            if ((unsigned)Pr < (unsigned)LTOK) *(u32x4*)(Yb + (rb + Pr) * 1024) = (u32x4){yw[0], yw[1], yw[2], yw[3]};
        }
    }
    if (pf && tid == 0) *uw = nxt;
    __syncthreads();
#undef B_VREAD
#undef B_KREAD
#undef B_KREADH
#undef B_GLDS
#undef B_SRC
#undef DMA_K1
#undef DMA_K2
#undef DMA_V
#undef B_WAITBAR
}


constexpr int A_KB = 0, A_KROW = 144, A_VB = A_KB + 384 * A_KROW, A_KM = A_VB + 384 * 128, A_VM = A_KM + 5 * 1024, A_TM = A_VM + 32 * 128, A_TR = A_TM + 4 * 1280, A_STG = A_TR + 4 * 1280, A_END = A_STG + 8 * 2048;
static_assert(A_END <= 143360, "A unit LDS map");
template <int ABL = 0>
__device__ __forceinline__ void attn_unit_a2(const Params& p, const Bufs& B, int layer, int b, int g, int qb, ATT_LAS unsigned char* lds, unsigned* ctr, volatile ATT_LAS unsigned* uw) {
    int tid_ = threadIdx.x; asm volatile("" : "+v"(tid_));
    const int tid = tid_, lane = tid & 63, r32 = lane & 31, hi = lane >> 5, wid = __builtin_amdgcn_readfirstlane(tid >> 6);
    const int hh = wid & 3, half = wid >> 2, h = 4 * g + hh;
    const size_t rb = (size_t)b * LTOK;
    const unsigned lds0 = (unsigned)(uintptr_t)lds;
    const int kbase = 128 * qb - 128;
    if (ABL == 12) { __syncthreads(); if (tid == 0) *uw = atomicAdd(ctr, 1u); __syncthreads(); return; }
    {
        const bf16_t* ka = B.KA() + rb * 128 + g * 64; const bf16_t* va_ = B.VA() + rb * 128 + g * 64;
        for (int pc = wid; pc < 54; pc += 8) { const int c = 64 * pc + lane, row = c / 9, col = c % 9; int kp = kbase + row; kp = kp < 0 ? 0 : (kp > LTOK - 1 ? LTOK - 1 : kp);
            glds16(ka + (size_t)kp * 128 + (col & 7) * 8, (unsigned)__builtin_amdgcn_readfirstlane((int)(lds0 + A_KB + pc * 1024))); }
        for (int pc = wid; pc < 48; pc += 8) { const int c = 64 * pc + lane, row = c >> 3, cs = (c & 7) ^ (((row >> 1) & 1) << 2); int kp = kbase + row; kp = kp < 0 ? 0 : (kp > LTOK - 1 ? LTOK - 1 : kp);
            glds16(va_ + (size_t)kp * 128 + cs * 8, (unsigned)__builtin_amdgcn_readfirstlane((int)(lds0 + A_VB + pc * 1024))); }
        if (wid < 5) { const int c = 64 * wid + lane, row = (c / 9) & 31, col = c % 9;
            glds16(ka + (size_t)row * 128 + (col & 7) * 8, (unsigned)__builtin_amdgcn_readfirstlane((int)(lds0 + A_KM + wid * 1024))); }
        else if (wid < 7) { const int pc = wid - 5; const int c = 64 * pc + lane, row = c >> 3, cs = (c & 7) ^ (((row >> 1) & 1) << 2);
            glds16(va_ + (size_t)row * 128 + cs * 8, (unsigned)__builtin_amdgcn_readfirstlane((int)(lds0 + A_VM + pc * 1024))); }
    }
    {
        const char* tsrc = (const char*)(B.ws + OFF_A2T) + (size_t)g * 10240 + lane * 16;
        glds16(tsrc + wid * 1024, (unsigned)__builtin_amdgcn_readfirstlane((int)(lds0 + A_TM + wid * 1024)));
        if (wid < 2) glds16(tsrc + (wid + 8) * 1024, (unsigned)__builtin_amdgcn_readfirstlane((int)(lds0 + A_TM + (wid + 8) * 1024)));
    }
    u32x4 qf_[4];
    { const int P0 = 128 * qb + 64 * half + r32, Pc0 = P0 < LTOK ? P0 : LTOK - 1;
#pragma unroll
      for (int ks = 0; ks < 4; ++ks) qf_[ks] = gload16(B.QA() + qfrag_blk(b, (P0 < LTOK ? P0 : LTOK - 1) >> 5, h, ks, hi, 4) + r32 * 8); }
    asm volatile("s_waitcnt vmcnt(0) lgkmcnt(0)" : "+v"(qf_[0]), "+v"(qf_[1]), "+v"(qf_[2]), "+v"(qf_[3]) :: "memory"); __builtin_amdgcn_s_barrier(); asm volatile("" ::: "memory");
    unsigned nxt = 0;
    const float sink2 = p.sink[layer * 8 + h] * LOG2E;
    const int q4 = (lane & 15) >> 2, p4 = lane & 3, g1 = (lane >> 4) & 1, swz = (q4 >> 1) & 1;
    const int vrd0 = (4 * hi + q4) * 128 + 32 * g1 + 8 * p4 + 64 * swz, vrd1 = (4 * hi + q4) * 128 + 32 * g1 + 8 * p4 + 64 * (1 - swz);
    const int krd = r32 * A_KROW + hi * 16;
    ATT_LAS const float* tmh = (ATT_LAS const float*)(lds + A_TM) + hh * 320; ATT_LAS const float* trh = (ATT_LAS const float*)(lds + A_TR) + hh * 320;
    ATT_LAS float* wsf = (ATT_LAS float*)(lds + A_STG + wid * 2048);
    const bf16x8 ones = (bf16x8){0x3f80, 0x3f80, 0x3f80, 0x3f80, 0x3f80, 0x3f80, 0x3f80, 0x3f80};
#pragma unroll
    for (int sbi = 0; sbi < (ABL == 11 ? 0 : 2); ++sbi) {
        const int sb = 2 * half + sbi, Pw = 128 * qb + 32 * sb;
        if (Pw >= LTOK) break;
        const int P = Pw + r32, Pc = P < LTOK ? P : LTOK - 1;
        const bf16x8 qf[4] = {__builtin_bit_cast(bf16x8, qf_[0]), __builtin_bit_cast(bf16x8, qf_[1]), __builtin_bit_cast(bf16x8, qf_[2]), __builtin_bit_cast(bf16x8, qf_[3])};
        u32x4 qn[4] = {qf_[0], qf_[1], qf_[2], qf_[3]}; u32x4 gp[4];
        const bool ok = P < LTOK; const size_t grow = rb + Pc;
        {
#pragma unroll
            for (int i = 0; i < 4; ++i) { const int Pg = Pw + (i & 1) * 16 + (lane >> 2);
                gp[i] = gload16(B.GAS() + (rb + (Pg < LTOK ? Pg : LTOK - 1)) * 512 + h * 64 + (i >> 1) * 32 + (lane & 3) * 8); }
            if (sbi == 0) { const int Pn = P + 32, Pnc = Pn < LTOK ? Pn : LTOK - 1;
#pragma unroll
                for (int ks = 0; ks < 4; ++ks) qn[ks] = gload16(B.QA() + qfrag_blk(b, Pnc >> 5, h, ks, hi, 4) + r32 * 8);
                if (tid == 0) nxt = atom_add_untracked(ctr, 1u); }
        }
        f32x16 o0, o1, lacc, negm;
#pragma unroll
        for (int r = 0; r < 16; ++r) { o0[r] = 0.f; o1[r] = 0.f; lacc[r] = 1.0f; negm[r] = -sink2; }
        asm volatile("" : "+v"(negm));
        float mhat = sink2;
#define A_SOFTPV(c, vbase, NKV) do { \
            float a_ = max3f(c[0], c[1], c[2]), b_ = max3f(c[3], c[4], c[5]); a_ = max3f(a_, c[6], c[7]); b_ = max3f(b_, c[8], c[9]); a_ = max3f(a_, c[10], c[11]); b_ = max3f(b_, c[12], c[13]); a_ = max3f(a_, c[14], c[15]); \
            float tmax = fmaxf(a_, b_); tmax = fmaxf(tmax, __shfl_xor(tmax, 32)); \
            if (__any(tmax > THR)) { const float dl = fmaxf(tmax, 0.f), f = __builtin_amdgcn_exp2f(-dl); mhat += dl; \
                _Pragma("unroll") for (int r = 0; r < 16; ++r) { c[r] -= dl; negm[r] = -mhat; } asm volatile("" : "+v"(negm)); \
                _Pragma("unroll") for (int r = 0; r < 16; ++r) { o0[r] *= f; o1[r] *= f; lacc[r] *= f; } } \
            _Pragma("unroll") for (int r = 0; r < 16; ++r) c[r] = __builtin_amdgcn_exp2f(c[r]); \
            _Pragma("unroll") for (int ks = 0; ks < NKV; ++ks) { \
                const bf16x8 pa = __builtin_bit_cast(bf16x8, (u32x4){cvtpk(c[8 * ks], c[8 * ks + 1]), cvtpk(c[8 * ks + 2], c[8 * ks + 3]), cvtpk(c[8 * ks + 4], c[8 * ks + 5]), cvtpk(c[8 * ks + 6], c[8 * ks + 7])}); \
                const s16x4 a0 = vtr((vbase) + vrd0 + ks * 2048), a1 = vtr((vbase) + vrd0 + ks * 2048 + 1024), e0 = vtr((vbase) + vrd1 + ks * 2048), e1 = vtr((vbase) + vrd1 + ks * 2048 + 1024); \
                const bf16x8 vf0 = (bf16x8){a0[0], a0[1], a0[2], a0[3], a1[0], a1[1], a1[2], a1[3]}, vf1 = (bf16x8){e0[0], e0[1], e0[2], e0[3], e1[0], e1[1], e1[2], e1[3]}; \
                o0 = __builtin_amdgcn_mfma_f32_32x32x16_bf16(vf0, pa, o0, 0, 0, 0); o1 = __builtin_amdgcn_mfma_f32_32x32x16_bf16(vf1, pa, o1, 0, 0, 0); \
                lacc = __builtin_amdgcn_mfma_f32_32x32x16_bf16(ones, pa, lacc, 0, 0, 0); } } while (0)
        {
            ATT_LAS const unsigned char* kb = lds + A_KM + krd;
            f32x16 c = __builtin_amdgcn_mfma_f32_32x32x16_bf16(*(ATT_LAS const bf16x8*)(kb), qf[0], negm, 0, 0, 0);
#pragma unroll
            for (int ks = 1; ks < 4; ++ks) c = __builtin_amdgcn_mfma_f32_32x32x16_bf16(*(ATT_LAS const bf16x8*)(kb + ks * 32), qf[ks], c, 0, 0, 0);
            const int d0 = 4 * hi - Pc;
#pragma unroll
            for (int r = 0; r < 16; ++r) { if (r < 8) { int ix = d0 + crow(r, 0) + 160; ix = ix < 0 ? 0 : ix; c[r] += trh[ix]; } else c[r] = -INFINITY; }
            A_SOFTPV(c, lds + A_VM, 1);
        }
#pragma unroll 1
        for (int j = 0; j < ((ABL == 7 || ABL == 10) ? 0 : 9); ++j) {
            const int blo = Pw - 128 + 32 * j;
            if (blo + 31 < NMETA || blo >= LTOK) continue;
            const int brow = 32 * (sb + j);
            ATT_LAS const unsigned char* kb = lds + A_KB + brow * A_KROW + krd;
            f32x16 c = __builtin_amdgcn_mfma_f32_32x32x16_bf16(*(ATT_LAS const bf16x8*)(kb), qf[0], negm, 0, 0, 0);
#pragma unroll
            for (int ks = 1; ks < 4; ++ks) c = __builtin_amdgcn_mfma_f32_32x32x16_bf16(*(ATT_LAS const bf16x8*)(kb + ks * 32), qf[ks], c, 0, 0, 0);
            const int d0 = 32 * j - 128 + 4 * hi - r32;
            ATT_LAS const float* tp = tmh + (d0 + 160);
            if (blo < NMETA || blo + 31 >= LTOK) {
#pragma unroll
                for (int r = 0; r < 16; ++r) { const int pk = blo + 4 * hi + crow(r, 0); c[r] = (pk >= NMETA && pk < LTOK) ? c[r] + tp[crow(r, 0)] : -INFINITY; }
            } else {
#pragma unroll
                for (int r = 0; r < 16; ++r) c[r] += tp[crow(r, 0)];
            }
            A_SOFTPV(c, lds + A_VB + brow * 128, 2);
        }
#undef A_SOFTPV
        asm volatile("s_waitcnt vmcnt(0)" : "+v"(gp[0]), "+v"(gp[1]), "+v"(gp[2]), "+v"(gp[3]), "+v"(qn[0]), "+v"(qn[1]), "+v"(qn[2]), "+v"(qn[3]), "+v"(nxt) :: "memory");
        if (ABL == 10) { if (o0[0] + o1[3] + lacc[2] == 12345.f) wsf[lane] = o0[1]; } else {
            const float inv = __builtin_amdgcn_rcpf(lacc[0]); float ss = 0.f;
            ATT_LAS unsigned char* stg = (ATT_LAS unsigned char*)wsf;
            const int sw = (r32 >> 2) & 3;
            bf16_t* Yb = (ABL ? (bf16_t*)(B.ws + WS_END) : B.Y()) + h * 64 + (lane & 3) * 8;
#pragma unroll
            for (int db = 0; db < 2; ++db) {
#pragma unroll
                for (int k = 0; k < 4; ++k) {
                    const float v0 = (db == 0 ? o0[4 * k] : o1[4 * k]) * inv, v1 = (db == 0 ? o0[4 * k + 1] : o1[4 * k + 1]) * inv, v2 = (db == 0 ? o0[4 * k + 2] : o1[4 * k + 2]) * inv, v3 = (db == 0 ? o0[4 * k + 3] : o1[4 * k + 3]) * inv;
                    ss += v0 * v0 + v1 * v1 + v2 * v2 + v3 * v3;
                    *(ATT_LAS u32x2*)(stg + r32 * 64 + ((k ^ sw) << 4) + 8 * hi) = (u32x2){cvtpk(v0, v1), cvtpk(v2, v3)};
                }
#pragma unroll
                for (int j = 0; j < 2; ++j) {
                    const int row = j * 16 + (lane >> 2), Pr = Pw + row;
                    const u32x4 ov = *(ATT_LAS const u32x4*)(stg + row * 64 + (((lane & 3) ^ ((row >> 2) & 3)) << 4));
                    const u32x4 gv = gp[db * 2 + j];
                    const unsigned ou[4] = {ov.x, ov.y, ov.z, ov.w}, gu[4] = {gv.x, gv.y, gv.z, gv.w}; unsigned yw[4];
#pragma unroll
                    for (int e = 0; e < 4; ++e) yw[e] = cvtpk(__uint_as_float(ou[e] << 16) * __uint_as_float(gu[e] << 16), __uint_as_float(ou[e] & 0xffff0000u) * __uint_as_float(gu[e] & 0xffff0000u));
                    if (Pr < LTOK) *(u32x4*)(Yb + (rb + Pr) * 1024 + db * 32) = (u32x4){yw[0], yw[1], yw[2], yw[3]};
                }
            }
            ss += __shfl_xor(ss, 32);
            if (ok && hi == 0) { float* sq = ABL ? (float*)(B.ws + WS_END + (size_t)MPAD * 2048) : B.ssqy(); sq[(size_t)h * MROWS + grow] = ss; }
        }
#pragma unroll
        for (int ks = 0; ks < 4; ++ks) qf_[ks] = qn[ks];
    }
    if (tid == 0) *uw = nxt;
    __syncthreads();
}

template <int ABL = 0>
__device__ __forceinline__ void attn_phase(const Params& p, const Bufs& B, int layer, ATT_LAS unsigned char* lds, int cidx = 0, int only = -1) {
    unsigned* ctr = (unsigned*)(p.ws + OFF_CTL) + 64 * (layer + 2 * cidx);
    volatile ATT_LAS unsigned* uw = (volatile ATT_LAS unsigned*)(lds + UWORD);
    const bool stat = (gridDim.x == 256);
    const bool dead_meta = (layer == 1);
    const int nst = stat ? 4 : 0, ubase = stat ? (dead_meta ? 1152 : 1024) : 0;
    const int cx = blockIdx.x & 7, cj = blockIdx.x >> 3;
    if (!stat) { if (threadIdx.x == 0) *uw = atomicAdd(ctr, 1u); __syncthreads(); }
    for (int it = 0;; ++it) {
        unsigned u; bool pf;
        if (it < nst) { u = (unsigned)(((it * 32 + cx * 4 + (cj >> 3)) << 3) + (cj & 7)); pf = (it == nst - 1); }
        else { u = ubase + *uw; pf = true; if (u >= (unsigned)NUNITS) break; }
        const bool skip = ((u < 1152) ? (only == 0) : (only == 1)) || (dead_meta && u >= 1024 && u < 1152);
        if (skip) { __syncthreads(); if (pf && threadIdx.x == 0) *uw = atomicAdd(ctr, 1u); __syncthreads(); continue; }
        if (u < 1152) { const int bh = u < 1024 ? (int)(u >> 3) : (int)u - 1024, qt = u < 1024 ? (int)(u & 7) : 8;
            const bool st_ = (it < nst) && only < 0;
            if (st_ && it + 1 < nst) attn_unit_b<ABL, true>(B, bh >> 3, bh & 7, qt, lds, ctr, uw, pf, it > 0);
            else attn_unit_b<ABL, false>(B, bh >> 3, bh & 7, qt, lds, ctr, uw, pf, st_ && it > 0); }
        else { const int i = u - 1152; int bg, qb; if (i < 512) { bg = i >> 4; qb = i & 15; } else { bg = i - 512; qb = 16; }
            attn_unit_a2<ABL>(p, B, layer, bg >> 1, bg & 1, qb, lds, ctr, uw); }
    }
}
}

__device__ __forceinline__ void phase_final(const Params& p, const Bufs& B) {
    const int lane = threadIdx.x & 63, gw = blockIdx.x * 8 + (threadIdx.x >> 6), NGW = gridDim.x * 8;
    for (int i0 = gw * 4; i0 < NBATCH * SEQ; i0 += NGW * 4) {
        uint2 hv[4][4]; float rs[4];
#pragma unroll
        for (int q = 0; q < 4; ++q) {
            const int i = i0 + q, b = i / SEQ, sq = i % SEQ, r = b * LTOK + NMETA + sq;
#pragma unroll
            for (int j = 0; j < 4; ++j) hv[q][j] = *(const uint2*)(B.H() + (size_t)r * DM + j * 256 + lane * 4);
            rs[q] = row_rs16(B.ssqh(), r, 1.0f / 1024.0f);
        }
#pragma unroll
        for (int j = 0; j < 4; ++j) {
            const int c = j * 256 + lane * 4; const float4 g = *(const float4*)(p.norm_f + c);
#pragma unroll
            for (int q = 0; q < 4; ++q) {
                float4 o; o.x = __uint_as_float(hv[q][j].x << 16) * rs[q] * g.x; o.y = __uint_as_float(hv[q][j].x & 0xffff0000u) * rs[q] * g.y;
                o.z = __uint_as_float(hv[q][j].y << 16) * rs[q] * g.z; o.w = __uint_as_float(hv[q][j].y & 0xffff0000u) * rs[q] * g.w;
                __builtin_nontemporal_store((nt_f4){o.x, o.y, o.z, o.w}, (nt_f4*)(p.out + (size_t)(i0 + q) * DM + c));
            }
        }
    }
}

constexpr int LDS_BYTES = 147456;

#define XB_TMO      128
#define XB_XCNT(j)  (256  + 64 * (j))
#define XB_XSUB(j)  (1280 + 64 * (j))
#define XB_XGEN(j)  (2304 + 64 * (j))
#define XB_TOP      3328
#define XB_TOPGEN   3392
#define XCD_BAR_WORDS 3456
#define XB_SPIN_CAP (1u << 18)
#define XB_LAS __attribute__((address_space(3)))
constexpr int BAR_WORD0 = 2048;
constexpr int LDS_BAR_OFF = 147456 - 64;
__device__ __forceinline__ unsigned xb_ld(unsigned* p)              { return __hip_atomic_load(p, __ATOMIC_RELAXED, __HIP_MEMORY_SCOPE_AGENT); }
__device__ __forceinline__ unsigned xb_add(unsigned* p, unsigned v) { return __hip_atomic_fetch_add(p, v, __ATOMIC_RELAXED, __HIP_MEMORY_SCOPE_AGENT); }
__device__ __forceinline__ unsigned xb_xcc_id() { return (unsigned)__builtin_amdgcn_s_getreg((3 << 11) | 20) & 0xFu; }
#define XB_SPIN(cond, bar) do { unsigned _sp = 0; while (cond) { __builtin_amdgcn_s_sleep(1); \
    if ((++_sp & 255u) == 0u) { if (xb_ld(&(bar)[XB_TMO])) break; if (_sp > XB_SPIN_CAP) { atomicAdd(&(bar)[XB_TMO], 1u); break; } } } } while (0)
__device__ __forceinline__ void xcd_barrier_post(unsigned* bar) { if (threadIdx.x == 0) (void)xb_add(&bar[XB_XCNT(xb_xcc_id())], 1u); }
__device__ __forceinline__ void xcd_barrier_complete(unsigned* bar, unsigned x, unsigned& nloc, unsigned& nx) {
    const unsigned G = gridDim.x * gridDim.y * gridDim.z;
    unsigned sum, cnt, mine, sp = 0u;
    for (;;) {
        sum = 0u; cnt = 0u; mine = 0u;
#pragma unroll
        for (unsigned j = 0; j < 16; ++j) { const unsigned c = xb_ld(&bar[XB_XCNT(j)]); sum += c; cnt += (c > 0u) ? 1u : 0u; mine = (j == x) ? c : mine; }
        if (sum == G) break;
        __builtin_amdgcn_s_sleep(1);
        if ((++sp & 255u) == 0u) { if (xb_ld(&bar[XB_TMO])) break; if (sp > XB_SPIN_CAP) { atomicAdd(&bar[XB_TMO], 1u); break; } }
    }
    nloc = mine > 0u ? mine : 1u; nx = cnt > 0u ? cnt : 1u;
}
__device__ __forceinline__ void xcd_barrier(unsigned* bar, volatile XB_LAS unsigned* st) {
    asm volatile("s_waitcnt vmcnt(0)" ::: "memory");
    __syncthreads();
    if (threadIdx.x == 0) {
        const unsigned x = xb_xcc_id();
        __builtin_amdgcn_s_waitcnt(0);
        unsigned nloc = st[0], nx = st[1];
        if (nloc == 0u) { xcd_barrier_complete(bar, x, nloc, nx); st[0] = nloc; st[1] = nx; }
        const unsigned old = xb_add(&bar[XB_XSUB(x)], 1u);
        const unsigned gen = old / nloc;
        if (old + 1u == (gen + 1u) * nloc) {
            __builtin_amdgcn_fence(__ATOMIC_RELEASE, "agent");
            asm volatile("s_waitcnt vmcnt(0)" ::: "memory");
            const unsigned og = xb_add(&bar[XB_TOP], 1u);
            const unsigned tg = og / nx;
            if (og + 1u == (tg + 1u) * nx) xb_add(&bar[XB_TOPGEN], 1u);
            else XB_SPIN(xb_ld(&bar[XB_TOPGEN]) == tg, bar);
            __builtin_amdgcn_fence(__ATOMIC_ACQUIRE, "agent");
            xb_add(&bar[XB_XGEN(x)], 1u);
            asm volatile("s_waitcnt vmcnt(0)" ::: "memory");
        } else {
            XB_SPIN(xb_ld(&bar[XB_XGEN(x)]) == gen, bar);
            __builtin_amdgcn_fence(__ATOMIC_ACQUIRE, "agent");
            asm volatile("s_waitcnt vmcnt(0)" ::: "memory");
        }
    }
    __syncthreads();
}

typedef const __attribute__((address_space(4))) Params* kparams_t;
__device__ __forceinline__ Params load_params() {
    kparams_t q = (kparams_t)__builtin_amdgcn_kernarg_segment_ptr(); asm volatile("" : "+s"(q));
    Params r;
    r.x = q->x; r.meta = q->meta; r.relb = q->relb; r.norm_in = q->norm_in; r.w_in = q->w_in; r.sink = q->sink; r.norm_q = q->norm_q; r.w_uq = q->w_uq;
    r.norm_kv = q->norm_kv; r.w_ukv = q->w_ukv; r.norm_oa = q->norm_oa; r.norm_ob = q->norm_ob; r.w_out = q->w_out; r.norm_f = q->norm_f; r.out = q->out; r.ws = q->ws;
    return r;
}
#if USE_CG_SYNC
#define GRID_SYNC() cg::this_grid().sync()
#else
#define GRID_SYNC() do { const Params pb_ = load_params(); xcd_barrier((unsigned*)(pb_.ws + OFF_CTL) + BAR_WORD0, (volatile XB_LAS unsigned*)((XB_LAS unsigned char*)lds_raw + LDS_BAR_OFF)); } while (0)
#endif
template <int l>
__device__ __forceinline__ void run_layer(unsigned char* lds_raw) {
    float* ldsf = (float*)lds_raw; PG8_LAS unsigned char* ldsl = (PG8_LAS unsigned char*)lds_raw;
    { const Params p = load_params(); const Bufs B = make_bufs(p.ws); phase_inproj(ldsl, p, B, l); }
    GRID_SYNC();
#if PROBE_REP == 1
    { const Params p = load_params(); const Bufs B = make_bufs(p.ws); phase_inproj(ldsl, p, B, l); }
    GRID_SYNC();
#endif
    { const Params p = load_params(); const Bufs B = make_bufs(p.ws); phase_upproj(ldsl, B, l); }
    GRID_SYNC();
#if PROBE_REP == 2
    { const Params p = load_params(); const Bufs B = make_bufs(p.ws); phase_upproj(ldsl, B, l); }
    GRID_SYNC();
#endif
    { const Params p = load_params(); const Bufs B = make_bufs(p.ws); att::attn_phase(p, B, l, ldsl); }
    GRID_SYNC();
#if PROBE_REP == 3
    { const Params p = load_params(); const Bufs B = make_bufs(p.ws); att::attn_phase(p, B, l, ldsl, 1); }
    GRID_SYNC();
#endif
#if PROBE_REP == 5 || PROBE_REP == 6
    { const Params p = load_params(); const Bufs B = make_bufs(p.ws); att::attn_phase<PROBE_ABL>(p, B, l, ldsl, 1, PROBE_REP == 5 ? 1 : 0); }
    GRID_SYNC();
#endif
#if PROBE_REP == 4
    GRID_SYNC(); GRID_SYNC(); GRID_SYNC(); GRID_SYNC(); GRID_SYNC();
#endif
    { const Params p = load_params(); const Bufs B = make_bufs(p.ws); phase_outproj(ldsl, B, l); }
    GRID_SYNC();
}
__global__ void __launch_bounds__(NTHREADS) fwd_kernel(Params p_unused) {
    extern __shared__ __attribute__((aligned(16))) unsigned char lds_raw[];
#if !USE_CG_SYNC
    if (threadIdx.x == 0) { volatile XB_LAS unsigned* st = (volatile XB_LAS unsigned*)((XB_LAS unsigned char*)lds_raw + LDS_BAR_OFF); st[0] = 0u; st[1] = 0u; }
    __syncthreads();
    { const Params p = load_params(); xcd_barrier_post((unsigned*)(p.ws + OFF_CTL) + BAR_WORD0); }
#endif
    { const Params p = load_params(); const Bufs B = make_bufs(p.ws); phase_prologue(p, B, (float*)lds_raw); }
    GRID_SYNC();
#if PROBE_REP == 7
    { const Params p = load_params(); const Bufs B = make_bufs(p.ws); phase_prologue(p, B, (float*)lds_raw); }
    GRID_SYNC();
#endif
    run_layer<0>(lds_raw);
    run_layer<1>(lds_raw);
    { const Params p = load_params(); const Bufs B = make_bufs(p.ws); phase_final(p, B); }
#if PROBE_REP == 8
    GRID_SYNC();
    { const Params p = load_params(); const Bufs B = make_bufs(p.ws); phase_final(p, B); }
#endif
}

extern "C" void kernel_launch(void* const* d_in, const int* in_sizes, int n_in, void* d_out, int out_size, void* d_ws, size_t ws_size, hipStream_t stream) {
    static int grid_blocks = 0;
    if (grid_blocks == 0) {
        if (n_in != 14 || ws_size < WS_END + (PROBE_ABL ? (size_t)MPAD * 2048 + (size_t)32 * MROWS * 4 : 0)) { fprintf(stderr, "kernel_launch: unexpected n_in %d or ws_size %zu (need %zu)\n", n_in, ws_size, (size_t)WS_END); grid_blocks = -1; return; }
        int dev = 0, cus = 0, per_cu = 0;
        hipGetDevice(&dev);
        hipDeviceGetAttribute(&cus, hipDeviceAttributeMultiprocessorCount, dev);
        hipFuncSetAttribute((const void*)fwd_kernel, hipFuncAttributeMaxDynamicSharedMemorySize, LDS_BYTES);
        hipOccupancyMaxActiveBlocksPerMultiprocessor(&per_cu, (const void*)fwd_kernel, NTHREADS, LDS_BYTES);
        if (per_cu < 1) { fprintf(stderr, "kernel_launch: occupancy query says %d blocks per CU\n", per_cu); per_cu = 1; }
        if (per_cu > 1) per_cu = 1;
        grid_blocks = cus * per_cu;
        (void)hipGetLastError();
    }
    if (grid_blocks < 0) return;
    Params p{};
    p.x = (const float*)d_in[0]; p.meta = (const float*)d_in[1]; p.relb = (const float*)d_in[2]; p.norm_in = (const float*)d_in[3]; p.w_in = (const float*)d_in[4];
    p.sink = (const float*)d_in[5]; p.norm_q = (const float*)d_in[6]; p.w_uq = (const float*)d_in[7]; p.norm_kv = (const float*)d_in[8]; p.w_ukv = (const float*)d_in[9];
    p.norm_oa = (const float*)d_in[10]; p.norm_ob = (const float*)d_in[11]; p.w_out = (const float*)d_in[12]; p.norm_f = (const float*)d_in[13];
    p.out = (float*)d_out; p.ws = (unsigned char*)d_ws;
    if (hipMemsetAsync((char*)d_ws + OFF_CTL, 0, CTL_BYTES, stream) != hipSuccess) { fprintf(stderr, "kernel_launch: memset of control words failed\n"); return; }
    void* args[] = {&p};
    hipError_t e = hipLaunchCooperativeKernel((const void*)fwd_kernel, dim3(grid_blocks), dim3(NTHREADS), args, LDS_BYTES, stream);
    if (e != hipSuccess) fprintf(stderr, "cooperative launch failed: %s (grid %d)\n", hipGetErrorString(e), grid_blocks);
}
```

Baseline: 1.160 ms.

## Hoist loads, use permlane swaps, prefetch attention operands across the fused kernel

Applies many small latency-hiding tweaks across phases. Global and LDS loads are hoisted ahead of their use: weight transpose values, row scalars, cos/sin tables, residual reads in outproj_tail, and K/V/bias fragments in window attention. Cross-lane xor shuffles become permlane16/32 swap builtins, gate and Y traffic get nontemporal and write-through cache hints, and the final norm handles 8 rows per wave. Zeroing of the ssqh partial rows moves to a vectorised grid-wide loop. The hoisting raises register pressure, which could cut occupancy or cause spills.

Measured after the change: 1.118 ms, median of 2. -3.6%, faster.

```diff
diff --git a/kernel.hip b/kernel.hip
--- a/kernel.hip
+++ b/kernel.hip
@@ -89,13 +89,16 @@
 }
 
 __device__ __forceinline__ void transpose_item(const float* W, int ldw, const float* gain, int k0, int kvalid, int srcbase, bool perm, bool zero, bf16_t* WT, int Kd, int n0, float* scr, int lane) {
-#pragma unroll 4
+    const int c = lane & 31, sc = srcbase + (perm ? ((c >> 1) + 16 * (c & 1)) : c);
+    float wv[32];
+#pragma unroll
     for (int i = 0; i < 32; ++i) {
-        const int kk = 2 * i + (lane >> 5), c = lane & 31, k = k0 + kk;
-        float v = 0.f;
-        if (!zero && k < kvalid) { const int sc = srcbase + (perm ? ((c >> 1) + 16 * (c & 1)) : c); v = W[(size_t)k * ldw + sc]; if (gain) v *= gain[k]; }
-        scr[kk * 33 + c] = v;
-    }
+        const int k = k0 + 2 * i + (lane >> 5); const bool ok = !zero && k < kvalid; const int kc = ok ? k : 0;
+        const float w = W[(size_t)kc * ldw + sc], g = gain ? gain[kc] : 1.0f;
+        wv[i] = ok ? w * g : 0.f;
+    }
+#pragma unroll
+    for (int i = 0; i < 32; ++i) scr[(2 * i + (lane >> 5)) * 33 + c] = wv[i];
     __builtin_amdgcn_s_waitcnt(0xc07f); asm volatile("" ::: "memory");
     const int c8 = lane & 7;
 #pragma unroll
@@ -174,10 +177,12 @@
                 *(uint2*)(B.H() + (size_t)r * DM + j * 256 + lane * 4) = o;
             }
             s = wave_sum(s);
-            if (lane < 16) B.ssqh()[(size_t)lane * MROWS + r] = lane == 0 ? s : 0.f;
-        }
-    }
+            if (lane == 0) B.ssqh()[r] = s;
+        }
+    }
+
     const int gt = blockIdx.x * NTHREADS + tid, NGT = gridDim.x * NTHREADS;
+    for (int i = gt * 4; i < 15 * MROWS; i += NGT * 4) *(float4*)(B.ssqh() + MROWS + i) = make_float4(0.f, 0.f, 0.f, 0.f);
     if (gt < 1024) ((unsigned*)(p.ws + OFF_CTL))[gt] = 0u;
     for (int i = gt; i < 64 * 512 / 8; i += NGT) ((uint4*)(B.VB() + (size_t)MROWS * 512))[i] = make_uint4(0u, 0u, 0u, 0u);
     for (int i = gt; i < LTOK * 16; i += NGT) {
@@ -205,6 +210,9 @@
 }
 
 
+__device__ __forceinline__ float xor32_max(float v) { const unsigned u = __float_as_uint(v); auto r = __builtin_amdgcn_permlane32_swap(u, u, false, false); return fmaxf(__uint_as_float(r[0]), __uint_as_float(r[1])); }
+__device__ __forceinline__ float xor16_sum(float v) { const unsigned u = __float_as_uint(v); auto r = __builtin_amdgcn_permlane16_swap(u, u, false, false); return __uint_as_float(r[0]) + __uint_as_float(r[1]); }
+__device__ __forceinline__ float xor32_sum(float v) { const unsigned u = __float_as_uint(v); auto r = __builtin_amdgcn_permlane32_swap(u, u, false, false); return __uint_as_float(r[0]) + __uint_as_float(r[1]); }
 namespace pg8 {
 #define PG8_LAS __attribute__((address_space(3)))
 typedef short bf16x8 __attribute__((ext_vector_type(8)));
@@ -330,8 +338,26 @@
 template <class F>
 __device__ __forceinline__ void fill_row_scalars(PG8_LAS unsigned char* lds, const StaticOrder& S, const F& f) {
     PG8_LAS float* xs = (PG8_LAS float*)(lds + XTRA_OFF);
-    Unit u; const int row = threadIdx.x & 255, j = threadIdx.x >> 8;
-    for (int i = 0; i < MAXU && S.next(i, u); ++i) xs[i * 512 + j * 256 + row] = f(j, u.pm * BM + row);
+    const int row = threadIdx.x & 255, half = threadIdx.x >> 8;
+    StaticOrder Sl = S; asm volatile("" : "+s"(Sl.c));
+    int pmv[MAXU]; bool okv[MAXU];
+#pragma unroll
+    for (int i = 0; i < MAXU; ++i) { Unit u; okv[i] = Sl.next(i, u); pmv[i] = okv[i] ? u.pm : 0; }
+#pragma unroll
+    for (int i = 1; i < MAXU; ++i) pmv[i] = okv[i] ? pmv[i] : pmv[0];
+    if (F::PAIR) {
+        float a[MAXU / 2], b[MAXU / 2];
+#pragma unroll
+        for (int q = 0; q < MAXU / 2; ++q) f.pair((half ? pmv[2 * q + 1] : pmv[2 * q]) * BM + row, a[q], b[q]);
+#pragma unroll
+        for (int q = 0; q < MAXU / 2; ++q) if (half ? okv[2 * q + 1] : okv[2 * q]) { xs[(2 * q + half) * 512 + row] = a[q]; xs[(2 * q + half) * 512 + 256 + row] = b[q]; }
+    } else {
+        float v[MAXU];
+#pragma unroll
+        for (int i = 0; i < MAXU; ++i) v[i] = f.one(half, pmv[i] * BM + row);
+#pragma unroll
+        for (int i = 0; i < MAXU; ++i) if (okv[i]) xs[i * 512 + half * 256 + row] = v[i];
+    }
     __syncthreads();
 }
 }
@@ -360,13 +386,25 @@
         else if (KIND == 2) { ld = 512; const int c = ((pn - 3) & 1) * 256 + cl; gg = (pn < 5 ? goa : gob) + c; d0 = (pn < 5 ? B.GAS() : B.GBS()) + r0 * 512 + c; d1 = d0 + 128; }
         else if (KIND == 3) { ld = 512; d0 = B.CQX() + r0 * 512 + cl; d1 = d0 + 128; }
         else { ld = 512; d0 = B.CQX() + r0 * 512 + 256 + cl; d1 = d0 + 128; }
+        float xsv[2][4];
+#pragma unroll
+        for (int ai = 0; ai < 2; ++ai)
+#pragma unroll
+            for (int m = 0; m < 4; ++m) xsv[ai][m] = xs[rl0 + ai * 128 + m * 16];
         f32x4 g[2][2];
         if (KIND == 2) { g[0][0] = *(const f32x4*)gg; g[0][1] = *(const f32x4*)(gg + 4); g[1][0] = *(const f32x4*)(gg + 128); g[1][1] = *(const f32x4*)(gg + 132); }
-#pragma unroll
-        for (int ai = 0; ai < 2; ++ai)
+        const int P0k = (int)(r0 % LTOK);
+#pragma unroll
+        for (int ai = 0; ai < 2; ++ai) {
+            f32x4 csv[4], snv[4];
+            if (KIND == 4 && wc == 0) {
+#pragma unroll
+                for (int m = 0; m < 4; ++m) { int pos = P0k + ai * 128 + m * 16; pos = pos >= LTOK ? pos - LTOK : pos;
+                    csv[m] = *(const f32x4*)(B.cosT() + pos * 16 + 4 * fq); snv[m] = *(const f32x4*)(B.sinT() + pos * 16 + 4 * fq); }
+            }
 #pragma unroll
             for (int m = 0; m < 4; ++m) {
-                const int ro = ai * 128 + m * 16; const float rs = xs[rl0 + ro];
+                const int ro = ai * 128 + m * 16; const float rs = xsv[ai][m];
                 float ssq = 0.f;
 #pragma unroll
                 for (int bj = 0; bj < 2; ++bj) {
@@ -388,8 +426,7 @@
                         ssq += (v0[0] * v0[0] + v0[1] * v0[1]) + (v0[2] * v0[2] + v0[3] * v0[3]) + (v1[0] * v1[0] + v1[1] * v1[1]) + (v1[2] * v1[2] + v1[3] * v1[3]);
                     if (KIND == 4 && bj == 1) {
                         if (wc == 0) {
-                            const int pos = (int)((r0 + ro) % LTOK);
-                            const f32x4 cs = *(const f32x4*)(B.cosT() + pos * 16 + 4 * fq), sn = *(const f32x4*)(B.sinT() + pos * 16 + 4 * fq);
+                            const f32x4 cs = csv[m], sn = snv[m];
                             const f32x4 a0 = v0, a1 = v1;
                             v0[0] = a0[0] * cs[0] - a0[1] * sn[0]; v0[1] = a0[1] * cs[0] + a0[0] * sn[0]; v0[2] = a0[2] * cs[1] - a0[3] * sn[1]; v0[3] = a0[3] * cs[1] + a0[2] * sn[1];
                             v1[0] = a1[0] * cs[2] - a1[1] * sn[2]; v1[1] = a1[1] * cs[2] + a1[0] * sn[2]; v1[2] = a1[2] * cs[3] - a1[3] * sn[3]; v1[3] = a1[3] * cs[3] + a1[2] * sn[3];
@@ -400,11 +437,12 @@
                     else *(u32x4*)((bj == 0 ? d0 : d1) + (size_t)ro * ld) = w;
                 }
                 if (KIND >= 3) {
-                    ssq += __shfl_xor(ssq, 16); ssq += __shfl_xor(ssq, 32);
+                    ssq = xor16_sum(ssq); ssq = xor32_sum(ssq);
                     if (fq == 0) B.ssqc()[(size_t)((KIND - 3) * 4 + wc) * MROWS + r0 + ro] = ssq;
                 }
                 asm volatile("" ::: "memory");
             }
+        }
     }
     __device__ __forceinline__ void operator()(const pg8::f32x4 (&acc)[2][2][4][2], const pg8::Unit& u, int wr, int wc, int fr, int fq, PG8_LAS const float* xs) const {
         const int pn = u.pn;
@@ -415,7 +453,9 @@
         else tile<4>(acc, u, wr, wc, fr, fq, xs);
     }
 };
-struct RowScalarH { const float* ssqh; __device__ __forceinline__ float operator()(int j, int r) const { return j == 0 ? row_rs16(ssqh, r, 1.0f / 1024.0f) : 0.f; } };
+struct RowScalarH { static constexpr bool PAIR = true; const float* ssqh;
+    __device__ __forceinline__ void pair(int r, float& x0, float& x1) const { x0 = row_rs16(ssqh, r, 1.0f / 1024.0f); x1 = 0.f; }
+    __device__ __forceinline__ float one(int, int) const { return 0.f; } };
 
 __device__ __forceinline__ void phase_inproj(PG8_LAS unsigned char* lds, const Params& p, const Bufs& B, int l) {
     pg8::Gemm g{B.H(), B.w1t() + (size_t)l * N1 * 1024, MROWS, N1, 1024}; pg8::StaticOrder S; S.init(MROWS, N1, gridDim.x, blockIdx.x);
@@ -442,13 +482,24 @@
         if (WHICH == 0) { if (pn < 2) { ld = 512; d0 = B.QBN() + r0 * 512 + pn * 256 + cl; } else { ld = 256; d0 = B.QBR() + r0 * 256 + cl; } }
         else { ld = 512; d0 = (pn < 2 ? B.KNB() : B.VB()) + r0 * 512 + (pn & 1) * 256 + cl; }
         const float sc = (WHICH == 0) ? QB_SCALE : 1.0f;
+        float xsv[2][4];
 #pragma unroll
         for (int ai = 0; ai < 2; ++ai)
 #pragma unroll
+            for (int m = 0; m < 4; ++m) xsv[ai][m] = xs[WHICH * 256 + rl0 + ai * 128 + m * 16];
+        const int P0q = (int)(r0 % LTOK);
+#pragma unroll
+        for (int ai = 0; ai < 2; ++ai) {
+            f32x4 csv[4], snv[4];
+            if (rope) {
+#pragma unroll
+                for (int m = 0; m < 4; ++m) { int pos = P0q + ai * 128 + m * 16; pos = pos >= LTOK ? pos - LTOK : pos;
+                    csv[m] = *(const f32x4*)(B.cosT() + pos * 16 + 4 * fq); snv[m] = *(const f32x4*)(B.sinT() + pos * 16 + 4 * fq); }
+            }
+#pragma unroll
             for (int m = 0; m < 4; ++m) {
-                const int ro = ai * 128 + m * 16; const float rs = xs[WHICH * 256 + rl0 + ro] * sc;
-                f32x4 cs, sn;
-                if (rope) { const int pos = (int)((r0 + ro) % LTOK); cs = *(const f32x4*)(B.cosT() + pos * 16 + 4 * fq); sn = *(const f32x4*)(B.sinT() + pos * 16 + 4 * fq); }
+                const int ro = ai * 128 + m * 16; const float rs = xsv[ai][m] * sc;
+                const f32x4 cs = csv[m], sn = snv[m];
 #pragma unroll
                 for (int bj = 0; bj < 2; ++bj) {
                     f32x4 v0 = acc[ai][bj][m][0] * rs, v1 = acc[ai][bj][m][1] * rs;
@@ -464,12 +515,15 @@
                 }
                 asm volatile("" ::: "memory");
             }
+        }
     }
     __device__ __forceinline__ void operator()(const pg8::f32x4 (&acc)[2][2][4][2], const pg8::Unit& u, int wr, int wc, int fr, int fq, PG8_LAS const float* xs) const {
         if (u.pn < 3) tile<0>(acc, u, u.pn, wr, wc, fr, fq, xs); else tile<1>(acc, u, u.pn - 3, wr, wc, fr, fq, xs);
     }
 };
-struct RowScalarC { const float* ssqc; __device__ __forceinline__ float operator()(int j, int r) const { return j == 0 ? rs_c(ssqc, 0, r, 1.0f / 256.0f) : rs_c(ssqc, 4, r, 1.0f / 128.0f); } };
+struct RowScalarC { static constexpr bool PAIR = false; const float* ssqc;
+    __device__ __forceinline__ float one(int j, int r) const { return rs_c(ssqc, 4 * j, r, j ? 1.0f / 128.0f : 1.0f / 256.0f); }
+    __device__ __forceinline__ void pair(int, float&, float&) const {} };
 __device__ __forceinline__ void phase_upproj(PG8_LAS unsigned char* lds, const Bufs& B, int l) {
     pg8::Gemm g{B.CQX(), B.w2() + (size_t)l * 1792 * 256, MROWS, 1792, 256, 512, 3, 256, 128}; pg8::StaticOrder S; S.init(MROWS, 1792, gridDim.x, blockIdx.x);
     pg8::fill_row_scalars(lds, S, RowScalarC{B.ssqc()});
@@ -480,10 +534,15 @@
     static constexpr bool PERM = true, HAS_MID = true;
     bf16_t* H; float* ssqh;
     __device__ __forceinline__ void mid(pg8::f32x4 (&acc)[2][2][4][2], int wr, int fr, PG8_LAS const float* xs) const {
+        float fv[2][4];
 #pragma unroll
         for (int ai = 0; ai < 2; ++ai)
 #pragma unroll
-            for (int m = 0; m < 4; ++m) { const float f = xs[ai * 128 + wr * 64 + m * 16 + fr];
+            for (int m = 0; m < 4; ++m) fv[ai][m] = xs[ai * 128 + wr * 64 + m * 16 + fr];
+#pragma unroll
+        for (int ai = 0; ai < 2; ++ai)
+#pragma unroll
+            for (int m = 0; m < 4; ++m) { const float f = fv[ai][m];
 #pragma unroll
                 for (int bj = 0; bj < 2; ++bj)
 #pragma unroll
@@ -494,6 +553,11 @@
         const int pn = u.pn, cl = wc * 32 + 8 * fq;
         const int rl0 = wr * 64 + fr; const size_t r0 = (size_t)u.pm * 256 + rl0;
         bf16_t* d0 = H + r0 * DM + pn * 256 + cl;
+        float rbv[2][4];
+#pragma unroll
+        for (int ai = 0; ai < 2; ++ai)
+#pragma unroll
+            for (int m = 0; m < 4; ++m) rbv[ai][m] = xs[256 + rl0 + ai * 128 + m * 16];
 #pragma unroll
         for (int ai = 0; ai < 2; ++ai) {
             u32x4 hv[4][2];
@@ -503,7 +567,7 @@
                 for (int bj = 0; bj < 2; ++bj) hv[m][bj] = *(const u32x4*)(d0 + bj * 128 + (size_t)(ai * 128 + m * 16) * DM);
 #pragma unroll
             for (int m = 0; m < 4; ++m) {
-                const int ro = ai * 128 + m * 16; const float rb = xs[256 + rl0 + ro];
+                const int ro = ai * 128 + m * 16; const float rb = rbv[ai][m];
                 float ssq = 0.f;
 #pragma unroll
                 for (int bj = 0; bj < 2; ++bj) {
@@ -516,7 +580,7 @@
                     u32x4 w; w.x = cvt_pk_bf16(v0[0], v0[1]); w.y = cvt_pk_bf16(v0[2], v0[3]); w.z = cvt_pk_bf16(v1[0], v1[1]); w.w = cvt_pk_bf16(v1[2], v1[3]);
                     *(u32x4*)dp = w;
                 }
-                ssq += __shfl_xor(ssq, 16); ssq += __shfl_xor(ssq, 32);
+                ssq = xor16_sum(ssq); ssq = xor32_sum(ssq);
                 if (fq == 0) ssqh[(size_t)(pn * 4 + wc) * MROWS + r0 + ro] = ssq;
             }
             asm volatile("" ::: "memory");
@@ -524,14 +588,16 @@
     }
 };
 struct RowScalarY {
+    static constexpr bool PAIR = true;
     const float* ssqy;
-    __device__ __forceinline__ float operator()(int j, int r) const {
+    __device__ __forceinline__ void pair(int r, float& x0, float& x1) const {
         float sa = 0.f, sb = 0.f;
 #pragma unroll
         for (int i = 0; i < 8; ++i) { sa += ssqy[(size_t)i * MROWS + r]; sb += ssqy[(size_t)(8 + i) * MROWS + r]; }
         const float ra = rsqrtf(sa * (1.0f / 512.0f) + EPS), rb = rsqrtf(sb * (1.0f / 512.0f) + EPS);
-        return j == 0 ? ra / rb : rb;
-    }
+        x0 = ra / rb; x1 = rb;
+    }
+    __device__ __forceinline__ float one(int, int) const { return 0.f; }
 };
 __device__ __forceinline__ void outproj_tail(PG8_LAS unsigned char* lds, const Bufs& B, int l) {
     typedef short bf16x8 __attribute__((ext_vector_type(8))); typedef float f32x4 __attribute__((ext_vector_type(4)));
@@ -548,6 +614,9 @@
             rsc[j * 16 + row] = rsqrtf(sa * (1.0f / 512.0f) + EPS);
         }
         const int fr = lane & 15, kq = lane >> 4;
+        const int row = tid >> 5, cp = tid & 31;
+        unsigned* hp = (unsigned*)(B.H() + (size_t)(r0 + row) * DM + n0 + 2 * cp);
+        const unsigned hv = *hp;
         f32x4 acc[4];
 #pragma unroll
         for (int cb = 0; cb < 4; ++cb) acc[cb] = (f32x4){0.f, 0.f, 0.f, 0.f};
@@ -565,12 +634,9 @@
 #pragma unroll
             for (int cb = 0; cb < 4; ++cb) part[wid * 1024 + row * 64 + cb * 16 + fr] = acc[cb][i] * sc; }
         __syncthreads();
-        const int row = tid >> 5, cp = tid & 31;
         float s0 = 0.f, s1 = 0.f;
 #pragma unroll
         for (int w = 0; w < 8; ++w) { s0 += part[w * 1024 + row * 64 + 2 * cp]; s1 += part[w * 1024 + row * 64 + 2 * cp + 1]; }
-        unsigned* hp = (unsigned*)(B.H() + (size_t)(r0 + row) * DM + n0 + 2 * cp);
-        const unsigned hv = *hp;
         const float v0 = __uint_as_float(hv << 16) + s0, v1 = __uint_as_float(hv & 0xffff0000u) + s1;
         *hp = pg8::cvt_pk_bf16(v0, v1);
         float ss = v0 * v0 + v1 * v1;
@@ -645,6 +711,8 @@
 typedef unsigned u32x2 __attribute__((ext_vector_type(2)));
 __device__ __forceinline__ u32x2 gload8(const void* p) { u32x2 r; asm volatile("global_load_dwordx2 %0, %1, off" : "=v"(r) : "v"(p) : "memory"); return r; }
 __device__ __forceinline__ unsigned atom_add_untracked(unsigned* p, unsigned v) { unsigned r; asm volatile("global_atomic_add %0, %1, %2, off sc0" : "=v"(r) : "v"(p), "v"(v) : "memory"); return r; }
+__device__ __forceinline__ void gstore16_wt(void* p, u32x4 v) { asm volatile("global_store_dwordx4 %0, %1, off sc1\n\ts_nop 1" :: "v"(p), "v"(v) : "memory"); }
+__device__ __forceinline__ u32x4 gload16_nt(const void* p) { u32x4 r; asm volatile("global_load_dwordx4 %0, %1, off nt" : "=v"(r) : "v"(p) : "memory"); return r; }
 __device__ __forceinline__ u32x4 gload16(const void* p) { u32x4 r; asm volatile("global_load_dwordx4 %0, %1, off" : "=v"(r) : "v"(p) : "memory"); return r; }
 __device__ __forceinline__ float max3f(float a, float b, float c) { float r; asm("v_max3_f32 %0, %1, %2, %3" : "=v"(r) : "v"(a), "v"(b), "v"(c)); return r; }
 __device__ __forceinline__ float rowmax32(const f32x16& p0, const f32x16& p1) {
@@ -652,7 +720,7 @@
 #pragma unroll
     for (int r = 4; r < 16; r += 4) { a = max3f(a, p0[r], p0[r + 1]); b = max3f(b, p0[r + 2], p0[r + 3]); a = max3f(a, p1[r], p1[r + 1]); b = max3f(b, p1[r + 2], p1[r + 3]); }
     float m = fmaxf(a, b);
-    return fmaxf(m, __shfl_xor(m, 32));
+    return xor32_max(m);
 }
 template <int ABL, bool HASNEXT = false>
 __device__ __forceinline__ void attn_unit_b(const Bufs& B, int b, int h, int qt, ATT_LAS unsigned char* lds, unsigned* ctr, volatile ATT_LAS unsigned* uw, bool pf, bool pre = false) {
@@ -670,7 +738,7 @@
         const bf16_t* knb = B.KNB() + (RB_) * 512 + (HH_) * 64; const bf16_t* ckr = B.CQX() + (RB_) * 512 + 256 + 128; \
         K1_ = kcol1 < 8 ? (const char*)(knb + (size_t)kkey1 * 512 + kcol1 * 8) : (const char*)(ckr + (size_t)kkey1 * 512 + ((kcol1 - 8) & 3) * 8); \
         const char* ks2 = kcol2 < 8 ? (const char*)(knb + (size_t)kkey2 * 512 + kcol2 * 8) : (const char*)(ckr + (size_t)kkey2 * 512 + ((kcol2 - 8) & 3) * 8); \
-        K2_ = (WD_) < 5 ? ks2 : K1_;                           \
+        K2_ = (WD_) < 5 ? ks2 : (const char*)knb;              \
         V1_ = (const char*)(B.VB() + (RB_) * 512 + (HH_) * 64 + vcs * 8 + (size_t)vkey * 512); \
     } while (0)
     const char* ks1; const char* ks2x; const char* vs1;
@@ -717,6 +785,7 @@
 #define SB() __builtin_amdgcn_sched_barrier(0)
 #define EXP2(x) x = __builtin_amdgcn_exp2f(x)
 #define B_KREADH(ks) do { kf[2 * (ks)] = *(ATT_LAS const bf16x8*)(kb_ + (ks) * 32); } while (0)
+#define B_KREADN(ks) do { kf[2 * (ks)] = *(ATT_LAS const bf16x8*)(kbn_ + (ks) * 32); kf[2 * (ks) + 1] = *(ATT_LAS const bf16x8*)(kbn_ + 32 * KROWB + (ks) * 32); } while (0)
 #define B_KREAD(ks) do { kf[2 * (ks)] = *(ATT_LAS const bf16x8*)(kb_ + (ks) * 32); kf[2 * (ks) + 1] = *(ATT_LAS const bf16x8*)(kb_ + 32 * KROWB + (ks) * 32); } while (0)
 #define VRD(i) va[i] = vtr(vb + (((i) & 2) ? vrd1 : vrd0) + ((i) >> 2) * 2048 + ((i) & 1) * 1024)
 #define PWG(g, C, base) pw[g] = (u32x4){cvtpk(C[base], C[base + 1]), cvtpk(C[base + 2], C[base + 3]), cvtpk(C[base + 4], C[base + 5]), cvtpk(C[base + 6], C[base + 7])}
@@ -728,12 +797,13 @@
 #define PVO1(ks) o1 = __builtin_amdgcn_mfma_f32_32x32x16_bf16(VF1(ks), __builtin_bit_cast(bf16x8, pw[ks]), o1, 0, 0, 0)
 #define PVL(ks)  lacc = __builtin_amdgcn_mfma_f32_32x32x16_bf16(ones, __builtin_bit_cast(bf16x8, pw[ks]), lacc, 0, 0, 0)
 #define MX3(P, lo) a_ = max3f(a_, P[lo], P[lo + 1]); b_ = max3f(b_, P[lo + 2], P[lo + 3])
-#define B_ITER(T, QKF, ISSM, MSKF, ENDW, CI0, CI1, CO0, CO1, HQ, LP) do { \
+#define B_ITER(T, QKF, ISSM, MSKF, ENDW, CI0, CI1, CO0, CO1, HQ, LP, KPRE, KNEXT) do { \
         if (wave_valid) { \
-            bf16x8 kf[2 * NKS]; s16x4 va[16]; u32x4 pw[4]; float a_ = 0.f, b_ = 0.f, tmax_ = 0.f; \
+            s16x4 va[16]; u32x4 pw[4]; float a_ = 0.f, b_ = 0.f, tmax_ = 0.f; \
             ATT_LAS const unsigned char* kb_ = lds + B_KRING + (((T) + 1) % B_NSK) * B_KSLOT + krd; \
+            ATT_LAS const unsigned char* kbn_ = lds + B_KRING + (((T) + 2) % B_NSK) * B_KSLOT + krd; \
             ATT_LAS const unsigned char* vb = lds + B_VRING + ((T) % B_NSV) * 8192; \
-            if (QKF) { if (HQ) { B_KREADH(0); B_KREADH(1); B_KREADH(2); } else { B_KREAD(0); B_KREAD(1); B_KREAD(2); } } \
+            if (QKF) { if (HQ) { B_KREADH(0); B_KREADH(1); B_KREADH(2); } else { if (!(KPRE)) B_KREAD(0); B_KREAD(1); B_KREAD(2); } } \
             VRD(0); VRD(1); VRD(2); VRD(3); \
             EXP2(CI0[0]); EXP2(CI0[1]); EXP2(CI0[2]); EXP2(CI0[3]); EXP2(CI0[4]); EXP2(CI0[5]); EXP2(CI0[6]); EXP2(CI0[7]); PWG(0, CI0, 0); \
             SB(); \
@@ -772,7 +842,7 @@
             if (!(LP)) PVO1(2); if (QKF) { MX3(CO0, 4); MX3(CO1, 4); } SB(); \
             if (!(LP)) PVL(2);  if (QKF) { MX3(CO0, 8); MX3(CO1, 8); } if (ISSM == 1) DMA_K1((T) + 4); SB(); \
             if (!(LP)) PVO0(3); if (QKF) { MX3(CO0, 12); MX3(CO1, 12); } SB(); \
-            if (!(LP)) PVO1(3); if (QKF) { tmax_ = fmaxf(a_, b_); tmax_ = fmaxf(tmax_, __shfl_xor(tmax_, 32)); } if (ISSM == 1) DMA_K2((T) + 4); SB(); \
+            if (!(LP)) PVO1(3); if (QKF) { tmax_ = xor32_max(fmaxf(a_, b_)); } if (ISSM == 1) DMA_K2((T) + 4); if (KNEXT) { B_KREADN(0); } SB(); \
             if (!(LP)) PVL(3);  if (ISSM == 1) DMA_V((T) + 3); SB(); \
             if (QKF) { \
                 if (__any(tmax_ > THR)) { \
@@ -791,19 +861,19 @@
     } while (0)
     unsigned nxt = 0; u32x4 gp[4];
     {
-        f32x16 n0, n1;
+        f32x16 n0, n1; bf16x8 kf[2 * NKS];
 #pragma unroll
         for (int r = 0; r < 16; ++r) { n0[r] = 0.f; n1[r] = 0.f; }
         static_assert(NT == 33, "tile-loop unrolling below assumes 33 tiles");
 #pragma unroll 1
-        for (int t = 0; t <= 28; t += 2) { B_ITER(t, true, 1, false, asm volatile("" ::: "memory"), c0, c1v, n0, n1, false, false); B_ITER(t + 1, true, 0, false, B_WAITBAR(0), n0, n1, c0, c1v, false, false); }
-        B_ITER(30, true, 2, false, asm volatile("" ::: "memory"), c0, c1v, n0, n1, false, false);
-        B_ITER(31, true, 0, true, B_WAITBAR(0), n0, n1, c0, c1v, true, false);
+        for (int t = 0; t <= 28; t += 2) { B_ITER(t, true, 1, false, asm volatile("" ::: "memory"), c0, c1v, n0, n1, false, false, false, true); B_ITER(t + 1, true, 0, false, B_WAITBAR(0), n0, n1, c0, c1v, false, false, true, false); }
+        B_ITER(30, true, 2, false, asm volatile("" ::: "memory"), c0, c1v, n0, n1, false, false, false, false);
+        B_ITER(31, true, 0, true, B_WAITBAR(0), n0, n1, c0, c1v, true, false, false, false);
         if (pf && tid == 0) nxt = atom_add_untracked(ctr, 1u);
 #pragma unroll
         for (int i = 0; i < 4; ++i) { const int Pg = Pw + i * 8 + (lane >> 3);
-            gp[i] = gload16(B.GBS() + (rb + (Pg < 0 ? 0 : (Pg < LTOK ? Pg : LTOK - 1))) * 512 + h * 64 + (lane & 7) * 8); }
-        B_ITER(32, false, 0, false, asm volatile("" ::: "memory"), c0, c1v, n0, n1, false, true);
+            gp[i] = gload16_nt(B.GBS() + (rb + (Pg < 0 ? 0 : (Pg < LTOK ? Pg : LTOK - 1))) * 512 + h * 64 + (lane & 7) * 8); }
+        B_ITER(32, false, 0, false, asm volatile("" ::: "memory"), c0, c1v, n0, n1, false, true, false, false);
     }
     if (HASNEXT) {
         asm volatile("s_waitcnt lgkmcnt(0)" ::: "memory"); __builtin_amdgcn_s_barrier(); asm volatile("" ::: "memory");
@@ -845,7 +915,7 @@
             ss += v0 * v0 + v1 * v1 + v2 * v2 + v3 * v3;
             *(ATT_LAS u32x2*)(stg + r32 * 128 + ((i ^ sw) << 4) + 8 * hi) = (u32x2){cvtpk(v0, v1), cvtpk(v2, v3)};
         }
-        ss += __shfl_xor(ss, 32);
+        ss = xor32_sum(ss);
         if ((unsigned)P < (unsigned)LTOK && hi == 0) { float* sq = ABL ? (float*)(B.ws + WS_END + (size_t)MPAD * 2048) : B.ssqy(); sq[(size_t)(8 + h) * MROWS + rowq] = ss; }
         bf16_t* Yb = (ABL ? (bf16_t*)(B.ws + WS_END) : B.Y()) + 512 + h * 64 + (lane & 7) * 8;
 #pragma unroll
@@ -855,13 +925,14 @@
             const unsigned ou[4] = {ov.x, ov.y, ov.z, ov.w}, gu[4] = {gp[i].x, gp[i].y, gp[i].z, gp[i].w}; unsigned yw[4];
 #pragma unroll
             for (int j = 0; j < 4; ++j) yw[j] = cvtpk(__uint_as_float(ou[j] << 16) * __uint_as_float(gu[j] << 16), __uint_as_float(ou[j] & 0xffff0000u) * __uint_as_float(gu[j] & 0xffff0000u));
-            if ((unsigned)Pr < (unsigned)LTOK) *(u32x4*)(Yb + (rb + Pr) * 1024) = (u32x4){yw[0], yw[1], yw[2], yw[3]};
+            if ((unsigned)Pr < (unsigned)LTOK) gstore16_wt(Yb + (rb + Pr) * 1024, (u32x4){yw[0], yw[1], yw[2], yw[3]});
         }
     }
     if (pf && tid == 0) *uw = nxt;
     __syncthreads();
 #undef B_VREAD
 #undef B_KREAD
+#undef B_KREADN
 #undef B_KREADH
 #undef B_GLDS
 #undef B_SRC
@@ -883,6 +954,7 @@
     const unsigned lds0 = (unsigned)(uintptr_t)lds;
     const int kbase = 128 * qb - 128;
     if (ABL == 12) { __syncthreads(); if (tid == 0) *uw = atomicAdd(ctr, 1u); __syncthreads(); return; }
+    const float sink2 = p.sink[layer * 8 + h] * LOG2E;
     {
         const bf16_t* ka = B.KA() + rb * 128 + g * 64; const bf16_t* va_ = B.VA() + rb * 128 + g * 64;
         for (int pc = wid; pc < 54; pc += 8) { const int c = 64 * pc + lane, row = c / 9, col = c % 9; int kp = kbase + row; kp = kp < 0 ? 0 : (kp > LTOK - 1 ? LTOK - 1 : kp);
@@ -905,7 +977,6 @@
       for (int ks = 0; ks < 4; ++ks) qf_[ks] = gload16(B.QA() + qfrag_blk(b, (P0 < LTOK ? P0 : LTOK - 1) >> 5, h, ks, hi, 4) + r32 * 8); }
     asm volatile("s_waitcnt vmcnt(0) lgkmcnt(0)" : "+v"(qf_[0]), "+v"(qf_[1]), "+v"(qf_[2]), "+v"(qf_[3]) :: "memory"); __builtin_amdgcn_s_barrier(); asm volatile("" ::: "memory");
     unsigned nxt = 0;
-    const float sink2 = p.sink[layer * 8 + h] * LOG2E;
     const int q4 = (lane & 15) >> 2, p4 = lane & 3, g1 = (lane >> 4) & 1, swz = (q4 >> 1) & 1;
     const int vrd0 = (4 * hi + q4) * 128 + 32 * g1 + 8 * p4 + 64 * swz, vrd1 = (4 * hi + q4) * 128 + 32 * g1 + 8 * p4 + 64 * (1 - swz);
     const int krd = r32 * A_KROW + hi * 16;
@@ -923,7 +994,7 @@
         {
 #pragma unroll
             for (int i = 0; i < 4; ++i) { const int Pg = Pw + (i & 1) * 16 + (lane >> 2);
-                gp[i] = gload16(B.GAS() + (rb + (Pg < LTOK ? Pg : LTOK - 1)) * 512 + h * 64 + (i >> 1) * 32 + (lane & 3) * 8); }
+                gp[i] = gload16_nt(B.GAS() + (rb + (Pg < LTOK ? Pg : LTOK - 1)) * 512 + h * 64 + (i >> 1) * 32 + (lane & 3) * 8); }
             if (sbi == 0) { const int Pn = P + 32, Pnc = Pn < LTOK ? Pn : LTOK - 1;
 #pragma unroll
                 for (int ks = 0; ks < 4; ++ks) qn[ks] = gload16(B.QA() + qfrag_blk(b, Pnc >> 5, h, ks, hi, 4) + r32 * 8);
@@ -936,7 +1007,7 @@
         float mhat = sink2;
 #define A_SOFTPV(c, vbase, NKV) do { \
             float a_ = max3f(c[0], c[1], c[2]), b_ = max3f(c[3], c[4], c[5]); a_ = max3f(a_, c[6], c[7]); b_ = max3f(b_, c[8], c[9]); a_ = max3f(a_, c[10], c[11]); b_ = max3f(b_, c[12], c[13]); a_ = max3f(a_, c[14], c[15]); \
-            float tmax = fmaxf(a_, b_); tmax = fmaxf(tmax, __shfl_xor(tmax, 32)); \
+            float tmax = xor32_max(fmaxf(a_, b_)); \
             if (__any(tmax > THR)) { const float dl = fmaxf(tmax, 0.f), f = __builtin_amdgcn_exp2f(-dl); mhat += dl; \
                 _Pragma("unroll") for (int r = 0; r < 16; ++r) { c[r] -= dl; negm[r] = -mhat; } asm volatile("" : "+v"(negm)); \
                 _Pragma("unroll") for (int r = 0; r < 16; ++r) { o0[r] *= f; o1[r] *= f; lacc[r] *= f; } } \
@@ -947,6 +1018,19 @@
                 const bf16x8 vf0 = (bf16x8){a0[0], a0[1], a0[2], a0[3], a1[0], a1[1], a1[2], a1[3]}, vf1 = (bf16x8){e0[0], e0[1], e0[2], e0[3], e1[0], e1[1], e1[2], e1[3]}; \
                 o0 = __builtin_amdgcn_mfma_f32_32x32x16_bf16(vf0, pa, o0, 0, 0, 0); o1 = __builtin_amdgcn_mfma_f32_32x32x16_bf16(vf1, pa, o1, 0, 0, 0); \
                 lacc = __builtin_amdgcn_mfma_f32_32x32x16_bf16(ones, pa, lacc, 0, 0, 0); } } while (0)
+#define A_SOFTPV_PRE(c, VA) do { \
+            float a_ = max3f(c[0], c[1], c[2]), b_ = max3f(c[3], c[4], c[5]); a_ = max3f(a_, c[6], c[7]); b_ = max3f(b_, c[8], c[9]); a_ = max3f(a_, c[10], c[11]); b_ = max3f(b_, c[12], c[13]); a_ = max3f(a_, c[14], c[15]); \
+            float tmax = xor32_max(fmaxf(a_, b_)); \
+            if (__any(tmax > THR)) { const float dl = fmaxf(tmax, 0.f), f = __builtin_amdgcn_exp2f(-dl); mhat += dl; \
+                _Pragma("unroll") for (int r = 0; r < 16; ++r) { c[r] -= dl; negm[r] = -mhat; } asm volatile("" : "+v"(negm)); \
+                _Pragma("unroll") for (int r = 0; r < 16; ++r) { o0[r] *= f; o1[r] *= f; lacc[r] *= f; } } \
+            _Pragma("unroll") for (int r = 0; r < 16; ++r) c[r] = __builtin_amdgcn_exp2f(c[r]); \
+            _Pragma("unroll") for (int ks = 0; ks < 2; ++ks) { \
+                const bf16x8 pa = __builtin_bit_cast(bf16x8, (u32x4){cvtpk(c[8 * ks], c[8 * ks + 1]), cvtpk(c[8 * ks + 2], c[8 * ks + 3]), cvtpk(c[8 * ks + 4], c[8 * ks + 5]), cvtpk(c[8 * ks + 6], c[8 * ks + 7])}); \
+                const s16x4 a0 = VA[4 * ks], a1 = VA[4 * ks + 1], e0 = VA[4 * ks + 2], e1 = VA[4 * ks + 3]; \
+                const bf16x8 vf0 = (bf16x8){a0[0], a0[1], a0[2], a0[3], a1[0], a1[1], a1[2], a1[3]}, vf1 = (bf16x8){e0[0], e0[1], e0[2], e0[3], e1[0], e1[1], e1[2], e1[3]}; \
+                o0 = __builtin_amdgcn_mfma_f32_32x32x16_bf16(vf0, pa, o0, 0, 0, 0); o1 = __builtin_amdgcn_mfma_f32_32x32x16_bf16(vf1, pa, o1, 0, 0, 0); \
+                lacc = __builtin_amdgcn_mfma_f32_32x32x16_bf16(ones, pa, lacc, 0, 0, 0); } } while (0)
         {
             ATT_LAS const unsigned char* kb = lds + A_KM + krd;
             f32x16 c = __builtin_amdgcn_mfma_f32_32x32x16_bf16(*(ATT_LAS const bf16x8*)(kb), qf[0], negm, 0, 0, 0);
@@ -963,20 +1047,31 @@
             if (blo + 31 < NMETA || blo >= LTOK) continue;
             const int brow = 32 * (sb + j);
             ATT_LAS const unsigned char* kb = lds + A_KB + brow * A_KROW + krd;
-            f32x16 c = __builtin_amdgcn_mfma_f32_32x32x16_bf16(*(ATT_LAS const bf16x8*)(kb), qf[0], negm, 0, 0, 0);
-#pragma unroll
-            for (int ks = 1; ks < 4; ++ks) c = __builtin_amdgcn_mfma_f32_32x32x16_bf16(*(ATT_LAS const bf16x8*)(kb + ks * 32), qf[ks], c, 0, 0, 0);
             const int d0 = 32 * j - 128 + 4 * hi - r32;
             ATT_LAS const float* tp = tmh + (d0 + 160);
+            bf16x8 kf[4];
+#pragma unroll
+            for (int ks = 0; ks < 4; ++ks) kf[ks] = *(ATT_LAS const bf16x8*)(kb + ks * 32);
+            float tb[16];
+#pragma unroll
+            for (int r = 0; r < 16; ++r) tb[r] = tp[crow(r, 0)];
+            s16x4 va[8];
+            { ATT_LAS const unsigned char* vb_ = lds + A_VB + brow * 128;
+#pragma unroll
+              for (int ks = 0; ks < 2; ++ks) { va[4 * ks] = vtr(vb_ + vrd0 + ks * 2048); va[4 * ks + 1] = vtr(vb_ + vrd0 + ks * 2048 + 1024); va[4 * ks + 2] = vtr(vb_ + vrd1 + ks * 2048); va[4 * ks + 3] = vtr(vb_ + vrd1 + ks * 2048 + 1024); } }
+            f32x16 c = __builtin_amdgcn_mfma_f32_32x32x16_bf16(kf[0], qf[0], negm, 0, 0, 0);
+#pragma unroll
+            for (int ks = 1; ks < 4; ++ks) c = __builtin_amdgcn_mfma_f32_32x32x16_bf16(kf[ks], qf[ks], c, 0, 0, 0);
             if (blo < NMETA || blo + 31 >= LTOK) {
 #pragma unroll
-                for (int r = 0; r < 16; ++r) { const int pk = blo + 4 * hi + crow(r, 0); c[r] = (pk >= NMETA && pk < LTOK) ? c[r] + tp[crow(r, 0)] : -INFINITY; }
+                for (int r = 0; r < 16; ++r) { const int pk = blo + 4 * hi + crow(r, 0); c[r] = (pk >= NMETA && pk < LTOK) ? c[r] + tb[r] : -INFINITY; }
             } else {
 #pragma unroll
-                for (int r = 0; r < 16; ++r) c[r] += tp[crow(r, 0)];
+                for (int r = 0; r < 16; ++r) c[r] += tb[r];
             }
-            A_SOFTPV(c, lds + A_VB + brow * 128, 2);
-        }
+            A_SOFTPV_PRE(c, va);
+        }
+#undef A_SOFTPV_PRE
 #undef A_SOFTPV
         asm volatile("s_waitcnt vmcnt(0)" : "+v"(gp[0]), "+v"(gp[1]), "+v"(gp[2]), "+v"(gp[3]), "+v"(qn[0]), "+v"(qn[1]), "+v"(qn[2]), "+v"(qn[3]), "+v"(nxt) :: "memory");
         if (ABL == 10) { if (o0[0] + o1[3] + lacc[2] == 12345.f) wsf[lane] = o0[1]; } else {
@@ -1000,10 +1095,10 @@
                     const unsigned ou[4] = {ov.x, ov.y, ov.z, ov.w}, gu[4] = {gv.x, gv.y, gv.z, gv.w}; unsigned yw[4];
 #pragma unroll
                     for (int e = 0; e < 4; ++e) yw[e] = cvtpk(__uint_as_float(ou[e] << 16) * __uint_as_float(gu[e] << 16), __uint_as_float(ou[e] & 0xffff0000u) * __uint_as_float(gu[e] & 0xffff0000u));
-                    if (Pr < LTOK) *(u32x4*)(Yb + (rb + Pr) * 1024 + db * 32) = (u32x4){yw[0], yw[1], yw[2], yw[3]};
+                    if (Pr < LTOK) gstore16_wt(Yb + (rb + Pr) * 1024 + db * 32, (u32x4){yw[0], yw[1], yw[2], yw[3]});
                 }
             }
-            ss += __shfl_xor(ss, 32);
+            ss = xor32_sum(ss);
             if (ok && hi == 0) { float* sq = ABL ? (float*)(B.ws + WS_END + (size_t)MPAD * 2048) : B.ssqy(); sq[(size_t)h * MROWS + grow] = ss; }
         }
 #pragma unroll
@@ -1040,10 +1135,10 @@
 
 __device__ __forceinline__ void phase_final(const Params& p, const Bufs& B) {
     const int lane = threadIdx.x & 63, gw = blockIdx.x * 8 + (threadIdx.x >> 6), NGW = gridDim.x * 8;
-    for (int i0 = gw * 4; i0 < NBATCH * SEQ; i0 += NGW * 4) {
-        uint2 hv[4][4]; float rs[4];
-#pragma unroll
-        for (int q = 0; q < 4; ++q) {
+    for (int i0 = gw * 8; i0 < NBATCH * SEQ; i0 += NGW * 8) {
+        uint2 hv[8][4]; float rs[8];
+#pragma unroll
+        for (int q = 0; q < 8; ++q) {
             const int i = i0 + q, b = i / SEQ, sq = i % SEQ, r = b * LTOK + NMETA + sq;
 #pragma unroll
             for (int j = 0; j < 4; ++j) hv[q][j] = *(const uint2*)(B.H() + (size_t)r * DM + j * 256 + lane * 4);
@@ -1053,7 +1148,7 @@
         for (int j = 0; j < 4; ++j) {
             const int c = j * 256 + lane * 4; const float4 g = *(const float4*)(p.norm_f + c);
 #pragma unroll
-            for (int q = 0; q < 4; ++q) {
+            for (int q = 0; q < 8; ++q) {
                 float4 o; o.x = __uint_as_float(hv[q][j].x << 16) * rs[q] * g.x; o.y = __uint_as_float(hv[q][j].x & 0xffff0000u) * rs[q] * g.y;
                 o.z = __uint_as_float(hv[q][j].y << 16) * rs[q] * g.z; o.w = __uint_as_float(hv[q][j].y & 0xffff0000u) * rs[q] * g.w;
                 __builtin_nontemporal_store((nt_f4){o.x, o.y, o.z, o.w}, (nt_f4*)(p.out + (size_t)(i0 + q) * DM + c));
```
